# Kernel tuning notes

Hardware: AMD Instinct MI355X
Metric: run time of the kernel (lower is better)

## Reference

```python
"""Hybrid bidirectional encoder trunk (DEPTH layers) applied to two request groups with shared weights.
Inputs: x_prompt (BATCH, SEQ, D_MODEL), x_sample (DEC_BATCH, DEC_SEQ, D_MODEL), weights (stacked over layers).
Outputs: (y_prompt (BATCH, SEQ, D_MODEL), y_sample (DEC_BATCH, DEC_SEQ, D_MODEL)).
Layer: x += 1/2 SwiGLU(RMSNorm x); x += Wo[sum_b sigmoid(g_b) * P_b(branch_b)]; x += 1/2 SwiGLU(RMSNorm x).
Branches (one combined input projection): A dilated sliding-window attention mixture,
B windowed GQA with sink logit, C 2-D neighbourhood attention on a GRID_W-wide token grid.
"""
import jax, jax.numpy as jnp
from jax import lax
import numpy as np


D_MODEL = 2048
BATCH = 1
SEQ = 8192
DEPTH = 4
DEC_BATCH = 2
DEC_SEQ = 4096

HEAD_DIM = 128
DILATED_GROUPS = ((128, 1), (512, 4), (2048, 16))
A_HEADS_PER_GROUP = 4
A_HEADS = A_HEADS_PER_GROUP * len(DILATED_GROUPS)
A_OUT = A_HEADS_PER_GROUP * HEAD_DIM
B_Q_HEADS = 8
B_KV_HEADS = 2
B_HALF_WINDOW = 128
B_OUT = B_Q_HEADS * HEAD_DIM
C_HEADS = 8
C_OUT = C_HEADS * HEAD_DIM
GRID_W = 64
NA_ROWS = 8
NA_COLS = 16
T5_BUCKETS = 32
T5_MAX_DIST = 1024
T5_HEADS = A_HEADS + B_Q_HEADS
D_FF = 5632
N_BRANCHES = 3
EPS = 1e-6
NEG_INF = -1e30
IN_SPLITS = (A_HEADS * HEAD_DIM, A_HEADS * HEAD_DIM, A_HEADS * HEAD_DIM,
             B_Q_HEADS * HEAD_DIM, B_KV_HEADS * HEAD_DIM, B_KV_HEADS * HEAD_DIM,
             C_HEADS * HEAD_DIM, C_HEADS * HEAD_DIM, C_HEADS * HEAD_DIM,
             N_BRANCHES * D_MODEL)
D_IN = sum(IN_SPLITS)


def rms_norm(x, g):
    xf = x.astype(jnp.float32)
    y = xf * lax.rsqrt(jnp.mean(xf * xf, axis=-1, keepdims=True) + EPS)
    return (y * g.astype(jnp.float32)).astype(x.dtype)


def swiglu_ffn(x, g, w_in, w_out):
    h = rms_norm(x, g)
    gate, up = jnp.split(h @ w_in, 2, axis=-1)
    return (jax.nn.silu(gate) * up) @ w_out


def t5_bucket(rel):
    """Bidirectional T5 bucket of relative offset rel = key_pos - query_pos (numpy int array)."""
    nb = T5_BUCKETS // 2
    max_exact = nb // 2
    sign = (rel > 0).astype(np.int32) * nb
    n = np.abs(rel)
    large = max_exact + (np.log(np.maximum(n, 1) / max_exact) / np.log(T5_MAX_DIST / max_exact)
                         * (nb - max_exact)).astype(np.int32)
    large = np.minimum(large, nb - 1)
    return sign + np.where(n < max_exact, n, large)


def band_attn(q, k, v, hw, bias):
    """Banded attention |key - query| <= hw, computed in blocks of hw queries against 3 key blocks.
    q: (N, L, Hq, dh); k, v: (N, L, Hkv, dh); bias: (Hq, hw, 3hw).
    Returns unnormalised numerator (N, L, Hq, dh), row max (N, L, Hq), denominator (N, L, Hq)."""
    n, L, hq, dh = q.shape
    hkv = k.shape[2]
    rep = hq // hkv
    blk = hw
    nb = -(-L // blk)
    lp = nb * blk
    qb = jnp.pad(q, ((0, 0), (0, lp - L), (0, 0), (0, 0))).reshape(n, nb, blk, hkv, rep, dh)
    kv_pad = ((0, 0), (blk, lp - L + blk), (0, 0), (0, 0))
    idx = np.arange(nb)[:, None] * blk + np.arange(3 * blk)[None, :]
    kb = jnp.pad(k, kv_pad)[:, idx]
    vb = jnp.pad(v, kv_pad)[:, idx]
    qpos = np.arange(nb)[:, None] * blk + np.arange(blk)[None, :]
    kpos = idx - blk
    valid = ((np.abs(kpos[:, None, :] - qpos[:, :, None]) <= hw)
             & (kpos[:, None, :] >= 0) & (kpos[:, None, :] < L))
    s = jnp.einsum('nbqgrd,nbkgd->nbgrqk', qb, kb, preferred_element_type=jnp.float32) * (dh ** -0.5)
    s = s + bias.astype(jnp.float32).reshape(hkv, rep, blk, 3 * blk)
    s = jnp.where(valid[None, :, None, None], s, NEG_INF)
    m = jnp.max(s, axis=-1)
    p = jnp.exp(s - m[..., None])
    den = jnp.sum(p, axis=-1)
    num = jnp.einsum('nbgrqk,nbkgd->nbqgrd', p, vb.astype(jnp.float32))
    num = num.reshape(n, lp, hq, dh)[:, :L]
    m = m.transpose(0, 1, 4, 2, 3).reshape(n, lp, hq)[:, :L]
    den = den.transpose(0, 1, 4, 2, 3).reshape(n, lp, hq)[:, :L]
    return num, m, den


def to_residue(x, d):
    b, L = x.shape[:2]
    y = x.reshape((b, L // d, d) + x.shape[2:])
    return jnp.swapaxes(y, 1, 2).reshape((b * d, L // d) + x.shape[2:])


def from_residue(y, d, b):
    y = y.reshape((b, d) + y.shape[1:])
    return jnp.swapaxes(y, 1, 2).reshape((b, -1) + y.shape[3:])


def dilated_attn(q, k, v, rel_bias):
    """LongNet-style mixture of dilations. q, k, v: (B, L, A_HEADS, dh) -> (B, L, A_OUT)."""
    b, L = q.shape[:2]
    nums, ms, dens = [], [], []
    for g, (w, d) in enumerate(DILATED_GROUPS):
        hw = w // (2 * d)
        sl = slice(g * A_HEADS_PER_GROUP, (g + 1) * A_HEADS_PER_GROUP)
        qg, kg, vg = to_residue(q[:, :, sl], d), to_residue(k[:, :, sl], d), to_residue(v[:, :, sl], d)
        rel = (np.arange(3 * hw)[None, :] - hw - np.arange(hw)[:, None]) * d
        bias = rel_bias[t5_bucket(rel)][:, :, sl].transpose(2, 0, 1)
        num, m, den = band_attn(qg, kg, vg, hw, bias)
        nums.append(from_residue(num, d, b))
        ms.append(from_residue(m, d, b))
        dens.append(from_residue(den, d, b))
    m_all = jnp.max(jnp.stack(ms), axis=0)
    wts = [jnp.exp(mg - m_all) for mg in ms]
    numer = sum(wg[..., None] * ng for wg, ng in zip(wts, nums))
    denom = sum(wg * dg for wg, dg in zip(wts, dens))
    return (numer / denom[..., None]).reshape(b, L, A_OUT)


def window_sink_attn(q, k, v, sink, rel_bias):
    """Windowed GQA (+-B_HALF_WINDOW) with per-head sink logit. q: (B, L, 8, dh), k, v: (B, L, 2, dh)."""
    b, L = q.shape[:2]
    hw = B_HALF_WINDOW
    rel = np.arange(3 * hw)[None, :] - hw - np.arange(hw)[:, None]
    bias = rel_bias[t5_bucket(rel)][:, :, A_HEADS:].transpose(2, 0, 1)
    num, m, den = band_attn(q, k, v, hw, bias)
    s = sink.astype(jnp.float32)
    m2 = jnp.maximum(m, s)
    a = jnp.exp(m - m2)
    o = num * a[..., None] / (den * a + jnp.exp(s - m2))[..., None]
    return o.reshape(b, L, B_OUT)


def neighborhood_attn(q, k, v, rpb):
    """2-D neighbourhood attention on a (ROWS, GRID_W) grid, window min(NA_ROWS,ROWS) x NA_COLS clamped
    inside the grid; per-head 2-D relative bias rpb (H, 2*NA_ROWS-1, 2*NA_COLS-1). q,k,v: (B, L, H, dh)."""
    b, L, h, dh = q.shape
    rows = L // GRID_W
    kr = min(NA_ROWS, rows)
    kc = NA_COLS
    ncb = GRID_W // kc
    ck = 2 * kc
    r = np.arange(rows)
    rs = np.clip(r - kr // 2, 0, rows - kr)
    key_rows = rs[:, None] + np.arange(kr)[None, :]
    cbi = np.arange(ncb)
    cs = np.clip(cbi * kc - kc // 2, 0, GRID_W - ck)
    key_cols = cs[:, None] + np.arange(ck)[None, :]
    tok = (key_rows[:, None, :, None] * GRID_W + key_cols[None, :, None, :]).reshape(rows, ncb, kr * ck)
    kg = k[:, tok]
    vg = v[:, tok]
    qb = q.reshape(b, rows, ncb, kc, h, dh)
    qcol = cbi[:, None] * kc + np.arange(kc)[None, :]
    qstart = np.clip(qcol - kc // 2, 0, GRID_W - kc)
    colvalid = ((key_cols[:, None, :] >= qstart[:, :, None])
                & (key_cols[:, None, :] < qstart[:, :, None] + kc))
    mask = np.broadcast_to(colvalid[:, :, None, :], (ncb, kc, kr, ck)).reshape(ncb, kc, kr * ck)
    dr_idx = key_rows - r[:, None] + NA_ROWS - 1
    dc_idx = np.clip(key_cols[:, None, :] - qcol[:, :, None] + kc - 1, 0, 2 * kc - 2)
    bias = rpb[:, dr_idx[:, None, None, :, None], dc_idx[None, :, :, None, :]]
    bias = bias.reshape(h, rows, ncb, kc, kr * ck).transpose(1, 2, 0, 3, 4).astype(jnp.float32)
    s = jnp.einsum('brcqhd,brckhd->brchqk', qb, kg, preferred_element_type=jnp.float32) * (dh ** -0.5)
    s = jnp.where(mask[None, None, :, None], s + bias[None], NEG_INF)
    p = jax.nn.softmax(s, axis=-1)
    o = jnp.einsum('brchqk,brckhd->brcqhd', p, vg.astype(jnp.float32))
    return o.reshape(b, L, C_OUT)


def token_mixer(x, norm_g, w_in, qk_g, sink, rpb, rel_bias, w_ba, w_bb, w_bc, w_o):
    b, L, _ = x.shape
    h = rms_norm(x, norm_g)
    parts = jnp.split(h @ w_in, np.cumsum(IN_SPLITS)[:-1].tolist(), axis=-1)
    qa, ka, va, qb, kb, vb, qc, kc, vc = [t.reshape(b, L, -1, HEAD_DIM) for t in parts[:9]]
    qa, ka = rms_norm(qa, qk_g[0]), rms_norm(ka, qk_g[1])
    qb, kb = rms_norm(qb, qk_g[2]), rms_norm(kb, qk_g[3])
    qc, kc = rms_norm(qc, qk_g[4]), rms_norm(kc, qk_g[5])
    o_a = dilated_attn(qa, ka, va, rel_bias).astype(x.dtype)
    o_b = window_sink_attn(qb, kb, vb, sink, rel_bias).astype(x.dtype)
    o_c = neighborhood_attn(qc, kc, vc, rpb).astype(x.dtype)
    gates = jax.nn.sigmoid(parts[9].astype(jnp.float32)).astype(x.dtype).reshape(b, L, N_BRANCHES, D_MODEL)
    z = gates[:, :, 0] * (o_a @ w_ba) + gates[:, :, 1] * (o_b @ w_bb) + gates[:, :, 2] * (o_c @ w_bc)
    return z @ w_o


def run_trunk(x, rel_bias, ffn1_norm, ffn1_w_in, ffn1_w_out, mix_norm, w_in, qk_norm, sink, rpb,
              w_branch_a, w_branch_b, w_branch_c, w_out, ffn2_norm, ffn2_w_in, ffn2_w_out):
    for l in range(DEPTH):
        x = x + 0.5 * swiglu_ffn(x, ffn1_norm[l], ffn1_w_in[l], ffn1_w_out[l])
        x = x + token_mixer(x, mix_norm[l], w_in[l], qk_norm[l], sink[l], rpb[l], rel_bias,
                            w_branch_a[l], w_branch_b[l], w_branch_c[l], w_out[l])
        x = x + 0.5 * swiglu_ffn(x, ffn2_norm[l], ffn2_w_in[l], ffn2_w_out[l])
    return x


def setup_inputs(seed: int = 0) -> dict:
    key = jax.random.key(seed)
    ks = jax.random.split(key, 19)

    def nrm(k, shape, scale):
        return jax.random.normal(k, shape, jnp.float32) * scale

    return {
        "x_prompt": nrm(ks[0], (BATCH, SEQ, D_MODEL), 1.0),
        "x_sample": nrm(ks[1], (DEC_BATCH, DEC_SEQ, D_MODEL), 1.0),
        "rel_bias": nrm(ks[2], (T5_BUCKETS, T5_HEADS), 0.2),
        "ffn1_norm": 1.0 + nrm(ks[3], (DEPTH, D_MODEL), 0.05),
        "ffn1_w_in": nrm(ks[4], (DEPTH, D_MODEL, 2 * D_FF), D_MODEL ** -0.5),
        "ffn1_w_out": nrm(ks[5], (DEPTH, D_FF, D_MODEL), 0.5 * D_FF ** -0.5),
        "mix_norm": 1.0 + nrm(ks[6], (DEPTH, D_MODEL), 0.05),
        "w_in": nrm(ks[7], (DEPTH, D_MODEL, D_IN), D_MODEL ** -0.5),
        "qk_norm": 1.0 + nrm(ks[8], (DEPTH, 6, HEAD_DIM), 0.05),
        "sink": nrm(ks[9], (DEPTH, B_Q_HEADS), 0.5),
        "rpb": nrm(ks[10], (DEPTH, C_HEADS, 2 * NA_ROWS - 1, 2 * NA_COLS - 1), 0.2),
        "w_branch_a": nrm(ks[11], (DEPTH, A_OUT, D_MODEL), A_OUT ** -0.5),
        "w_branch_b": nrm(ks[12], (DEPTH, B_OUT, D_MODEL), B_OUT ** -0.5),
        "w_branch_c": nrm(ks[13], (DEPTH, C_OUT, D_MODEL), C_OUT ** -0.5),
        "w_out": nrm(ks[14], (DEPTH, D_MODEL, D_MODEL), 0.5 * D_MODEL ** -0.5),
        "ffn2_norm": 1.0 + nrm(ks[15], (DEPTH, D_MODEL), 0.05),
        "ffn2_w_in": nrm(ks[16], (DEPTH, D_MODEL, 2 * D_FF), D_MODEL ** -0.5),
        "ffn2_w_out": nrm(ks[17], (DEPTH, D_FF, D_MODEL), 0.5 * D_FF ** -0.5),
    }


def reference(x_prompt, x_sample, rel_bias, ffn1_norm, ffn1_w_in, ffn1_w_out, mix_norm, w_in, qk_norm,
              sink, rpb, w_branch_a, w_branch_b, w_branch_c, w_out, ffn2_norm, ffn2_w_in, ffn2_w_out):
    y_prompt = run_trunk(x_prompt, rel_bias, ffn1_norm, ffn1_w_in, ffn1_w_out, mix_norm, w_in, qk_norm,
                         sink, rpb, w_branch_a, w_branch_b, w_branch_c, w_out, ffn2_norm, ffn2_w_in,
                         ffn2_w_out)
    y_sample = run_trunk(x_sample, rel_bias, ffn1_norm, ffn1_w_in, ffn1_w_out, mix_norm, w_in, qk_norm,
                         sink, rpb, w_branch_a, w_branch_b, w_branch_c, w_out, ffn2_norm, ffn2_w_in,
                         ffn2_w_out)
    return (y_prompt, y_sample)
```

## Files before the change

kernel.hip:

```cpp
#include <hip/hip_runtime.h>
#include <cstdio>
#include <cstdint>

#ifndef ONE_LAUNCH
#define ONE_LAUNCH 1
#endif

#ifndef FAST_MASK
#define FAST_MASK 7
#endif
#ifndef NORM_ON_LOAD
#define NORM_ON_LOAD 0
#endif
typedef unsigned long long u64;
namespace pg8 {
#define PG8_LAS __attribute__((address_space(3)))
typedef unsigned short bf16_t;
typedef short bf16x8 __attribute__((ext_vector_type(8)));
typedef float f32x4 __attribute__((ext_vector_type(4)));
typedef unsigned u32x4 __attribute__((ext_vector_type(4)));
typedef unsigned u32x2 __attribute__((ext_vector_type(2)));
constexpr int BM = 256, BK = 64, HALF = 128, HTB = HALF * BK * 2, STAGE_BYTES = 8 * HTB, NXCD = 8, WGM = 8;

__host__ __device__ __forceinline__ int lds_byte(int r, int c) { const int st = (r >> 4) * 2 + (c >> 5), rr = r & 15, cc = c & 31, ob = rr * 64 + cc * 2; return st * 1024 + (ob ^ (((ob >> 9) & 1) << 5)); }
__host__ __device__ __forceinline__ void stage_rc(int b, int& R, int& C) { const int st = b / 1024, sb = b % 1024, swz = sb ^ (((sb >> 9) & 1) << 5); R = (st >> 1) * 16 + swz / 64; C = (st & 1) * 32 + (swz % 64) / 2; }
__host__ __device__ __forceinline__ int perm32(int rho) { const int n = rho >> 4, i = rho & 15; return 8 * (i >> 2) + 4 * n + (i & 3); }

struct Unit { int pm, pn; };
struct Gemm { const bf16_t* A; const bf16_t* Bt; int M, N, K; };

struct StaticOrder {
    int nM, nN, nwg, G, c;
    __host__ __device__ void init(int M, int N, int G_, int c_) { nM = M / BM; nN = N / BM; nwg = nM * nN; G = G_; c = c_; }
    __host__ __device__ bool next(int i, Unit& u) const {
        const long L = (long)i * G + c; if (L >= nwg) return false;
        int wgid = (int)L; { const int q = nwg / NXCD, r = nwg % NXCD, xcd = wgid % NXCD, off = wgid / NXCD; wgid = (xcd < r ? xcd * (q + 1) : r * (q + 1) + (xcd - r) * q) + off; }
        const int nig = WGM * nN, gid = wgid / nig, fm = gid * WGM, gsz = (nM - fm) < WGM ? (nM - fm) : WGM;
        u.pm = fm + ((wgid % nig) % gsz); u.pn = (wgid % nig) / gsz; return true;
    }
    __device__ __forceinline__ void a_ready(const Unit&) const {}
    __device__ __forceinline__ void done(const Unit&) const {}
};

__device__ __forceinline__ unsigned cvt_pk_bf16(float lo, float hi) { unsigned r; asm volatile("v_cvt_pk_bf16_f32 %0, %1, %2" : "=v"(r) : "v"(lo), "v"(hi)); return r; }
__device__ __forceinline__ float bf_lo(unsigned w) { return __uint_as_float(w << 16); }
__device__ __forceinline__ float bf_hi(unsigned w) { return __uint_as_float(w & 0xffff0000u); }

template <class Epi, class Sched, bool ALIGN_EPI = false, bool SP2 = false>
__device__ __forceinline__ void gemm_phase(PG8_LAS unsigned char* lds, const Gemm g, const Sched& S, const Epi& E, const int tid  ) {
    const int wid = __builtin_amdgcn_readfirstlane(tid >> 6), lane = tid & 63, wr = wid >> 2, wc = wid & 3, fr = lane & 15, fq = lane >> 4;
    const int K = g.K, nt = K / BK;
    unsigned voffA[2], voffB[2];
#pragma unroll
    for (int i = 0; i < 2; ++i) { int R, C; stage_rc(tid * 16 + i * 8192, R, C); const int Rb = Epi::PERM ? ((R & ~31) + perm32(R & 31)) : R;
        voffA[i] = (unsigned)(R * K + C) * 2u; voffB[i] = (unsigned)(Rb * K + C) * 2u; }
    const size_t kstep = (size_t)(BK * 2);
    const size_t hstep = (size_t)HALF * K * 2;
    const size_t tstep = 2 * hstep;
    const unsigned ldsw = (unsigned)wid * 1024u;
    const int aoff = lds_byte(wr * 64 + fr, fq * 8), boff = lds_byte(wc * 32 + fr, fq * 8);
#define PG8_SA(b, h) (((b) * 2 + (h)) * HTB)
#define PG8_SB(b, h) ((4 + (b) * 2 + (h)) * HTB)
#define PG8_STAGE(bufoff, gbase, voff) do { _Pragma("unroll") for (int _i = 0; _i < 2; ++_i) \
        __builtin_amdgcn_global_load_lds((const unsigned*)((const char*)(gbase) + (voff)[_i]), (PG8_LAS unsigned*)(lds + (bufoff) + ldsw + _i * 8192), 16, 0, 0); } while (0)
#define PG8_LDA(dst, b, h) do { _Pragma("unroll") for (int m = 0; m < 4; ++m) _Pragma("unroll") for (int k = 0; k < 2; ++k) dst[m][k] = *(const PG8_LAS bf16x8*)(lds + PG8_SA(b, h) + aoff + m * 2048 + k * 1024); } while (0)
#define PG8_LDB(dst, b, h) do { _Pragma("unroll") for (int n = 0; n < 2; ++n) _Pragma("unroll") for (int k = 0; k < 2; ++k) dst[n][k] = *(const PG8_LAS bf16x8*)(lds + PG8_SB(b, h) + boff + n * 2048 + k * 1024); } while (0)
#define PG8_MMA(ai, bj, At, Bt) do { __builtin_amdgcn_s_setprio(1); _Pragma("unroll") for (int m = 0; m < 4; ++m) _Pragma("unroll") for (int n = 0; n < 2; ++n) _Pragma("unroll") for (int k = 0; k < 2; ++k) \
        acc[ai][bj][m][n] = __builtin_amdgcn_mfma_f32_16x16x32_bf16(Bt[n][k], At[m][k], acc[ai][bj][m][n], 0, 0, 0); __builtin_amdgcn_s_setprio(0); } while (0)
#define PG8_WAIT_V(n) asm volatile("s_waitcnt vmcnt(" #n ")" ::: "memory")
#define PG8_WAIT_L(n) asm volatile("s_waitcnt lgkmcnt(" #n ")" ::: "memory")
#define PG8_BAR __builtin_amdgcn_s_barrier()
#define PG8_SCHED __builtin_amdgcn_sched_barrier(0)
    Unit cur, nxt; int ui = 0;
    if (!S.next(0, cur)) return;
    f32x4 acc[2][2][4][2];
#pragma unroll
    for (int a = 0; a < 2; ++a)
#pragma unroll
        for (int b = 0; b < 2; ++b)
#pragma unroll
            for (int m = 0; m < 4; ++m)
#pragma unroll
                for (int n = 0; n < 2; ++n) acc[a][b][m][n] = (f32x4){0.f, 0.f, 0.f, 0.f};
    bf16x8 At[4][2], B0[2][2], B1[2][2];
    const char* cA = (const char*)g.A + (size_t)cur.pm * tstep; const char* cB = (const char*)g.Bt + (size_t)cur.pn * tstep;
    S.a_ready(cur);
    if constexpr (SP2) {
        PG8_STAGE(PG8_SB(0, 0), cB, voffB); PG8_STAGE(PG8_SB(0, 1), cB + hstep, voffB); PG8_STAGE(PG8_SA(0, 0), cA, voffA); PG8_STAGE(PG8_SA(0, 1), cA + hstep, voffA);
        if (wr == 1) PG8_BAR;
        PG8_WAIT_V(2); PG8_BAR;
        PG8_STAGE(PG8_SB(1, 0), cB + kstep, voffB); PG8_STAGE(PG8_SA(1, 0), cA + kstep, voffA); PG8_STAGE(PG8_SB(1, 1), cB + hstep + kstep, voffB);
        PG8_WAIT_V(6); PG8_BAR;
    } else {
        PG8_STAGE(PG8_SB(0, 0), cB, voffB); PG8_STAGE(PG8_SA(0, 0), cA, voffA); PG8_STAGE(PG8_SB(0, 1), cB + hstep, voffB); PG8_STAGE(PG8_SA(0, 1), cA + hstep, voffA);
        if (wr == 1) PG8_BAR;
        PG8_WAIT_V(4); PG8_BAR;
        PG8_STAGE(PG8_SB(1, 0), cB + kstep, voffB); PG8_STAGE(PG8_SA(1, 0), cA + kstep, voffA); PG8_STAGE(PG8_SB(1, 1), cB + hstep + kstep, voffB);
        PG8_WAIT_V(6); PG8_BAR;
    }
    for (;;) {
        const bool has_next = S.next(ui + 1, nxt);
        const char* nA = has_next ? (const char*)g.A + (size_t)nxt.pm * tstep : cA; const char* nB = has_next ? (const char*)g.Bt + (size_t)nxt.pn * tstep : cB;
        for (int t = 0; t < nt; t += 2) {
            const bool last = (t == nt - 2);
            const char* a1 = cA + (size_t)(t + 1) * kstep;
            const char* a2 = last ? nA : cA + (size_t)(t + 2) * kstep; const char* b2 = last ? nB : cB + (size_t)(t + 2) * kstep;
            const char* a3 = a2 + kstep; const char* b3 = b2 + kstep;
            if (last && has_next) S.a_ready(nxt);
            if constexpr (Epi::MID) { if (t == Epi::MID_T0 || t == Epi::MID_T1) E.mid(acc, cur, t, wr, wc, fr, fq); }
            if constexpr (SP2) {
            PG8_LDB(B0, 0, 0); PG8_LDB(B1, 0, 1); PG8_SCHED; PG8_LDA(At, 0, 0); PG8_STAGE(PG8_SA(1, 1), a1 + hstep, voffA);
            PG8_WAIT_V(8); PG8_WAIT_L(0); PG8_BAR; PG8_MMA(0, 0, At, B0); PG8_MMA(0, 1, At, B1); PG8_BAR; PG8_SCHED;
            PG8_LDA(At, 0, 1); PG8_STAGE(PG8_SB(0, 0), b2, voffB); PG8_STAGE(PG8_SB(0, 1), b2 + hstep, voffB); PG8_STAGE(PG8_SA(0, 0), a2, voffA);
            PG8_WAIT_V(8); PG8_WAIT_L(0); PG8_BAR; PG8_MMA(1, 0, At, B0); PG8_MMA(1, 1, At, B1); PG8_BAR; PG8_SCHED;
            PG8_LDB(B0, 1, 0); PG8_LDB(B1, 1, 1); PG8_SCHED; PG8_LDA(At, 1, 0); PG8_STAGE(PG8_SA(0, 1), a2 + hstep, voffA);
            PG8_WAIT_V(8); PG8_WAIT_L(0); PG8_BAR; PG8_MMA(0, 0, At, B0); PG8_MMA(0, 1, At, B1); PG8_BAR; PG8_SCHED;
            PG8_LDA(At, 1, 1); PG8_STAGE(PG8_SB(1, 0), b3, voffB); PG8_STAGE(PG8_SB(1, 1), b3 + hstep, voffB); PG8_STAGE(PG8_SA(1, 0), a3, voffA);
            PG8_WAIT_V(8); PG8_WAIT_L(0); PG8_BAR; PG8_MMA(1, 0, At, B0); PG8_MMA(1, 1, At, B1); PG8_BAR; PG8_SCHED;
            } else {
            PG8_LDB(B0, 0, 0); PG8_SCHED; PG8_LDA(At, 0, 0); PG8_STAGE(PG8_SA(1, 1), a1 + hstep, voffA);
            PG8_WAIT_L(8); PG8_BAR; PG8_WAIT_L(0); PG8_MMA(0, 0, At, B0); PG8_BAR; PG8_SCHED;
            PG8_LDB(B1, 0, 1); PG8_STAGE(PG8_SB(0, 0), b2, voffB);
            PG8_BAR; PG8_WAIT_L(0); PG8_MMA(0, 1, At, B1); PG8_BAR;
            PG8_LDA(At, 0, 1); PG8_STAGE(PG8_SA(0, 0), a2, voffA);
            PG8_BAR; PG8_WAIT_L(0); PG8_MMA(1, 0, At, B0); PG8_BAR; PG8_SCHED;
            PG8_STAGE(PG8_SB(0, 1), b2 + hstep, voffB);
            PG8_WAIT_V(6); PG8_BAR; PG8_MMA(1, 1, At, B1); PG8_BAR;
            PG8_LDB(B0, 1, 0); PG8_SCHED; PG8_LDA(At, 1, 0); PG8_STAGE(PG8_SA(0, 1), a2 + hstep, voffA);
            PG8_WAIT_L(8); PG8_BAR; PG8_WAIT_L(0); PG8_MMA(0, 0, At, B0); PG8_BAR; PG8_SCHED;
            PG8_LDB(B1, 1, 1); PG8_STAGE(PG8_SB(1, 0), b3, voffB);
            PG8_BAR; PG8_WAIT_L(0); PG8_MMA(0, 1, At, B1); PG8_BAR;
            PG8_LDA(At, 1, 1); PG8_STAGE(PG8_SA(1, 0), a3, voffA);
            PG8_BAR; PG8_WAIT_L(0); PG8_MMA(1, 0, At, B0); PG8_BAR; PG8_SCHED;
            PG8_STAGE(PG8_SB(1, 1), b3 + hstep, voffB);
            PG8_WAIT_V(6); PG8_BAR; PG8_MMA(1, 1, At, B1); PG8_BAR;
            }
        }
        if constexpr (ALIGN_EPI) { if (wr == 0) PG8_BAR; }
        E(acc, cur, wr, wc, fr, fq); S.done(cur);
        if (!has_next) break;
#pragma unroll
        for (int a = 0; a < 2; ++a)
#pragma unroll
            for (int b = 0; b < 2; ++b)
#pragma unroll
                for (int m = 0; m < 4; ++m)
#pragma unroll
                    for (int n = 0; n < 2; ++n) acc[a][b][m][n] = (f32x4){0.f, 0.f, 0.f, 0.f};
        cur = nxt; cA = nA; cB = nB; ++ui;
        if constexpr (ALIGN_EPI) { if (wr == 1) PG8_BAR; }
    }
    PG8_WAIT_V(0);
    if constexpr (!ALIGN_EPI) { if (wr == 0) PG8_BAR; }
    PG8_BAR;
#undef PG8_SA
#undef PG8_SB
#undef PG8_STAGE
#undef PG8_LDA
#undef PG8_LDB
#undef PG8_MMA
#undef PG8_WAIT_V
#undef PG8_WAIT_L
#undef PG8_BAR
#undef PG8_SCHED
}
}

constexpr int M = 16384, D = 2048, FF = 5632, NIN = 15360, KBR = 2560, DEPTH = 4;
constexpr int NWAVES = 8;
constexpr float EPS = 1e-6f;
constexpr float SSQ_SCALE = 16777216.0f;
typedef unsigned short bf16;
typedef pg8::f32x4 f32x4;
typedef pg8::u32x4 u32x4;
typedef pg8::u32x2 u32x2;
#define LAS __attribute__((address_space(3)))

constexpr size_t MiB = 1u << 20;
constexpr size_t WS_CTL = 0, CTL_ZERO_BYTES = 4 * MiB;
constexpr size_t WS_RSQ = 1 * MiB;
constexpr size_t WS_W = 8 * MiB, W_LAYER = 210 * MiB;
constexpr size_t W_1A = 0, W_1B = 44 * MiB, W_IN = 66 * MiB, W_BR = 126 * MiB, W_O = 136 * MiB, W_2A = 144 * MiB, W_2B = 188 * MiB;
constexpr size_t WS_XB = 848 * MiB;
constexpr size_t WS_ACT = 912 * MiB;
constexpr size_t WS_QA = WS_ACT, WS_KA = WS_QA + 48 * MiB, WS_VA = WS_KA + 48 * MiB, WS_QB = WS_VA + 48 * MiB, WS_KB = WS_QB + 32 * MiB, WS_VB = WS_KB + 8 * MiB,
                 WS_QC = WS_VB + 8 * MiB, WS_KC = WS_QC + 32 * MiB, WS_VC = WS_KC + 32 * MiB, WS_G = WS_VC + 32 * MiB;
constexpr size_t WS_O = WS_ACT + 480 * MiB;
constexpr size_t WS_OAG = WS_O + 80 * MiB;
constexpr size_t WS_LSE = WS_OAG + 48 * MiB;
constexpr size_t WS_Z = WS_LSE + 1 * MiB;
constexpr size_t WS_END = WS_Z + 64 * MiB;
static_assert(WS_G + (size_t)M * 6144 * 2 == WS_O, "QKVG map");
static_assert(WS_W + 4 * W_LAYER == WS_XB, "weight map");
constexpr int CW_BAR = 4096;

constexpr int RING_BYTES = 131072, MISC_OFF = RING_BYTES + 320, LDS_BYTES = 147456;

#define XB_TMO      128
#define XB_XCNT(j)  (256  + 64 * (j))
#define XB_XSUB(j)  (1280 + 64 * (j))
#define XB_XGEN(j)  (2304 + 64 * (j))
#define XB_TOP      3328
#define XB_TOPGEN   3392
#define XCD_BAR_WORDS 3456
#define XB_SPIN_CAP (1u << 22)
__device__ __forceinline__ unsigned xb_ld(unsigned* p)              { return __hip_atomic_load(p, __ATOMIC_RELAXED, __HIP_MEMORY_SCOPE_AGENT); }
__device__ __forceinline__ unsigned xb_add(unsigned* p, unsigned v) { return __hip_atomic_fetch_add(p, v, __ATOMIC_RELAXED, __HIP_MEMORY_SCOPE_AGENT); }
__device__ __forceinline__ unsigned xb_xcc_id() { return (unsigned)__builtin_amdgcn_s_getreg((3 << 11) | 20) & 0xFu; }
#define XB_SPIN(cond, bar) do { unsigned _sp = 0; while (cond) { __builtin_amdgcn_s_sleep(1); \
    if ((++_sp & 255u) == 0u) { if (xb_ld(&(bar)[XB_TMO])) break; if (_sp > XB_SPIN_CAP) { atomicAdd(&(bar)[XB_TMO], 1u); break; } } } } while (0)
struct XcdBarrier { unsigned* bar; unsigned x; volatile LAS unsigned* st; };
__device__ __forceinline__ XcdBarrier xcd_barrier_post(unsigned* bar, volatile LAS unsigned* st, int tid) {
    XcdBarrier b; b.bar = bar; b.x = xb_xcc_id(); b.st = st;
    if (tid == 0) (void)xb_add(&bar[XB_XCNT(b.x)], 1u);
    return b;
}
__device__ __forceinline__ void xcd_barrier_complete(unsigned* bar, unsigned x, unsigned& nloc, unsigned& nx) {
    const unsigned G = gridDim.x * gridDim.y * gridDim.z;
    unsigned sum, cnt, mine, sp = 0u;
    for (;;) {
        sum = 0u; cnt = 0u; mine = 0u;
#pragma unroll
        for (unsigned j = 0; j < 16; ++j) { const unsigned c = xb_ld(&bar[XB_XCNT(j)]); sum += c; cnt += (c > 0u) ? 1u : 0u; mine = (j == x) ? c : mine; }
        if (sum == G) break;
        __builtin_amdgcn_s_sleep(1);
        if ((++sp & 255u) == 0u) { if (xb_ld(&bar[XB_TMO])) break; if (sp > XB_SPIN_CAP) { atomicAdd(&bar[XB_TMO], 1u); break; } }
    }
    nloc = mine > 0u ? mine : 1u; nx = cnt > 0u ? cnt : 1u;
}
__device__ __forceinline__ void xcd_barrier(const XcdBarrier& b, int tid) {
    asm volatile("s_waitcnt vmcnt(0)" ::: "memory");
    __syncthreads();
    if (tid == 0) {
        unsigned* bar = b.bar;
        __builtin_amdgcn_s_waitcnt(0);
        unsigned nloc = b.st[0], nx = b.st[1];
        if (nloc == 0u) { xcd_barrier_complete(bar, b.x, nloc, nx); b.st[0] = nloc; b.st[1] = nx; }
        const unsigned old = xb_add(&bar[XB_XSUB(b.x)], 1u);
        const unsigned gen = old / nloc;
        if (old + 1u == (gen + 1u) * nloc) {
            __builtin_amdgcn_fence(__ATOMIC_RELEASE, "agent");
            asm volatile("s_waitcnt vmcnt(0)" ::: "memory");
            const unsigned og = xb_add(&bar[XB_TOP], 1u);
            const unsigned tg = og / nx;
            if (og + 1u == (tg + 1u) * nx) xb_add(&bar[XB_TOPGEN], 1u);
            else XB_SPIN(xb_ld(&bar[XB_TOPGEN]) == tg, bar);
            __builtin_amdgcn_fence(__ATOMIC_ACQUIRE, "agent");
            xb_add(&bar[XB_XGEN(b.x)], 1u);
            asm volatile("s_waitcnt vmcnt(0)" ::: "memory");
        } else {
            XB_SPIN(xb_ld(&bar[XB_XGEN(b.x)]) == gen, bar);
            __builtin_amdgcn_fence(__ATOMIC_ACQUIRE, "agent");
            asm volatile("s_waitcnt vmcnt(0)" ::: "memory");
        }
    }
    __syncthreads();
}

#define LDS_WAIT() asm volatile("s_waitcnt lgkmcnt(0)" ::: "memory")
__device__ __forceinline__ unsigned f2bf(float f) { unsigned u = __builtin_bit_cast(unsigned, f); return (u + 0x7fffu + ((u >> 16) & 1u)) >> 16; }
__device__ __forceinline__ unsigned pk2(float lo, float hi) { return f2bf(lo) | (f2bf(hi) << 16); }
__device__ __forceinline__ float bf_lo(unsigned w) { return __uint_as_float(w << 16); }
__device__ __forceinline__ float bf_hi(unsigned w) { return __uint_as_float(w & 0xffff0000u); }
__device__ __forceinline__ float wave_sum(float v) {
#pragma unroll
    for (int o = 1; o < 64; o <<= 1) v += __shfl_xor(v, o);
    return v;
}
__device__ __forceinline__ float wave_max(float v) {
#pragma unroll
    for (int o = 1; o < 64; o <<= 1) v = fmaxf(v, __shfl_xor(v, o));
    return v;
}
__device__ __forceinline__ float rstd_row(const u64* rsq, int row) {
    const u64 v = rsq[row];
    return rsqrtf((float)v * (1.0f / (SSQ_SCALE * (float)D)) + EPS);
}
__device__ __forceinline__ float sigmoidf_(float x) { return 1.0f / (1.0f + __expf(-x)); }

struct EpiUp {
    static constexpr bool PERM = true, MID = false; static constexpr int MID_T0 = -1, MID_T1 = -1;
    bf16* act; const u64* rsq;
    __device__ __forceinline__ void mid(f32x4 (&)[2][2][4][2], const pg8::Unit&, int, int, int, int, int) const {}
    __device__ __forceinline__ void operator()(const f32x4 (&acc)[2][2][4][2], const pg8::Unit& u, int wr, int wc, int fr, int fq) const {
        const int row0 = u.pm * 256 + wr * 64 + fr, col0 = u.pn * 128 + wc * 32 + 8 * fq;
#pragma unroll
        for (int ai = 0; ai < 2; ++ai)
#pragma unroll
            for (int m = 0; m < 4; ++m) {
                const int row = row0 + ai * 128 + m * 16; const float rs = rstd_row(rsq, row);
                float o[8];
#pragma unroll
                for (int n = 0; n < 2; ++n)
#pragma unroll
                    for (int j = 0; j < 4; ++j) { const float gt = acc[ai][0][m][n][j] * rs, up = acc[ai][1][m][n][j] * rs; o[4 * n + j] = gt * sigmoidf_(gt) * up; }
                u32x4 w; w.x = pg8::cvt_pk_bf16(o[0], o[1]); w.y = pg8::cvt_pk_bf16(o[2], o[3]); w.z = pg8::cvt_pk_bf16(o[4], o[5]); w.w = pg8::cvt_pk_bf16(o[6], o[7]);
                *(u32x4*)(act + (size_t)row * FF + col0) = w;
            }
    }
};
template <int HALFSC> struct EpiRes {
    static constexpr bool PERM = true, MID = false; static constexpr int MID_T0 = -1, MID_T1 = -1;
    float* x; bf16* xb; u64* rsq_next;
    __device__ __forceinline__ void mid(f32x4 (&)[2][2][4][2], const pg8::Unit&, int, int, int, int, int) const {}
    __device__ __forceinline__ void operator()(const f32x4 (&acc)[2][2][4][2], const pg8::Unit& u, int wr, int wc, int fr, int fq) const {
        const float sc = HALFSC ? 0.5f : 1.0f;
        const int row0 = u.pm * 256 + wr * 64 + fr, col0 = u.pn * 256 + wc * 32 + 8 * fq;
#pragma unroll
        for (int ai = 0; ai < 2; ++ai)
#pragma unroll
            for (int m = 0; m < 4; ++m) {
                const int row = row0 + ai * 128 + m * 16; float ssq = 0.f;
#pragma unroll
                for (int bj = 0; bj < 2; ++bj) {
                    float* p = x + (size_t)row * D + col0 + bj * 128;
                    f32x4 a = *(const f32x4*)p, b = *(const f32x4*)(p + 4);
                    a = a + acc[ai][bj][m][0] * sc; b = b + acc[ai][bj][m][1] * sc;
                    *(f32x4*)p = a; *(f32x4*)(p + 4) = b;
                    ssq += (a[0] * a[0] + a[1] * a[1]) + (a[2] * a[2] + a[3] * a[3]) + (b[0] * b[0] + b[1] * b[1]) + (b[2] * b[2] + b[3] * b[3]);
                    u32x4 w; w.x = pg8::cvt_pk_bf16(a[0], a[1]); w.y = pg8::cvt_pk_bf16(a[2], a[3]); w.z = pg8::cvt_pk_bf16(b[0], b[1]); w.w = pg8::cvt_pk_bf16(b[2], b[3]);
                    *(u32x4*)(xb + (size_t)row * D + col0 + bj * 128) = w;
                }
                ssq += __shfl_xor(ssq, 16); ssq += __shfl_xor(ssq, 32);
                if (fq == 0) __hip_atomic_fetch_add(rsq_next + row, (u64)(ssq * SSQ_SCALE), __ATOMIC_RELAXED, __HIP_MEMORY_SCOPE_AGENT);
            }
    }
};
struct EpiIn {
    static constexpr bool PERM = true, MID = false; static constexpr int MID_T0 = -1, MID_T1 = -1;
    unsigned char* ws; const u64* rsq;
    __device__ __forceinline__ void mid(f32x4 (&)[2][2][4][2], const pg8::Unit&, int, int, int, int, int) const {}
    __device__ __forceinline__ void operator()(const f32x4 (&acc)[2][2][4][2], const pg8::Unit& u, int wr, int wc, int fr, int fq) const {
        const int c = u.pn; size_t off; int ldc, lc; bool gate = false;
        if (c < 6) { off = WS_QA; ldc = 1536; lc = c; } else if (c < 12) { off = WS_KA; ldc = 1536; lc = c - 6; } else if (c < 18) { off = WS_VA; ldc = 1536; lc = c - 12; }
        else if (c < 22) { off = WS_QB; ldc = 1024; lc = c - 18; } else if (c == 22) { off = WS_KB; ldc = 256; lc = 0; } else if (c == 23) { off = WS_VB; ldc = 256; lc = 0; }
        else if (c < 28) { off = WS_QC; ldc = 1024; lc = c - 24; } else if (c < 32) { off = WS_KC; ldc = 1024; lc = c - 28; } else if (c < 36) { off = WS_VC; ldc = 1024; lc = c - 32; }
        else { off = WS_G; ldc = 6144; lc = c - 36; gate = true; }
        bf16* dst = (bf16*)(ws + off);
        const int row0 = u.pm * 256 + wr * 64 + fr, col0 = lc * 256 + wc * 32 + 8 * fq;
#pragma unroll
        for (int ai = 0; ai < 2; ++ai)
#pragma unroll
            for (int m = 0; m < 4; ++m) {
                const int row = row0 + ai * 128 + m * 16; const float rs = rstd_row(rsq, row);
#pragma unroll
                for (int bj = 0; bj < 2; ++bj) {
                    f32x4 a = acc[ai][bj][m][0] * rs, b = acc[ai][bj][m][1] * rs;
                    if (gate) {
#pragma unroll
                        for (int j = 0; j < 4; ++j) { a[j] = fmaxf(sigmoidf_(a[j]), 1e-30f); b[j] = fmaxf(sigmoidf_(b[j]), 1e-30f); }
                    }
                    u32x4 w; w.x = pg8::cvt_pk_bf16(a[0], a[1]); w.y = pg8::cvt_pk_bf16(a[2], a[3]); w.z = pg8::cvt_pk_bf16(b[0], b[1]); w.w = pg8::cvt_pk_bf16(b[2], b[3]);
                    *(u32x4*)(dst + (size_t)row * ldc + col0 + bj * 128) = w;
                }
            }
    }
};
struct EpiBr {
    static constexpr bool PERM = true, MID = true; static constexpr int MID_T0 = 8, MID_T1 = 24;
    const bf16* G; bf16* z;
    __device__ __forceinline__ void mid(f32x4 (&acc)[2][2][4][2], const pg8::Unit& u, int t, int wr, int wc, int fr, int fq) const {
        const bf16* ga = G + (t == MID_T0 ? 0 : 2048);
        int frx = fr, fqx = fq; asm volatile("" : "+v"(frx), "+v"(fqx));
        const int row0 = u.pm * 256 + wr * 64 + frx, col0 = u.pn * 256 + wc * 32 + 8 * fqx;
#pragma unroll
        for (int ai = 0; ai < 2; ++ai)
#pragma unroll
            for (int m = 0; m < 4; ++m) {
                const int row = row0 + ai * 128 + m * 16;
#pragma unroll
                for (int bj = 0; bj < 2; ++bj) {
                    const bf16* p = ga + (size_t)row * 6144 + col0 + bj * 128;
                    const u32x4 na = *(const u32x4*)p, nb = *(const u32x4*)(p + 2048);
#pragma unroll
                    for (int j = 0; j < 2; ++j) {
                        acc[ai][bj][m][0][2 * j]     *= bf_lo(na[j]) / bf_lo(nb[j]);
                        acc[ai][bj][m][0][2 * j + 1] *= bf_hi(na[j]) / bf_hi(nb[j]);
                        acc[ai][bj][m][1][2 * j]     *= bf_lo(na[2 + j]) / bf_lo(nb[2 + j]);
                        acc[ai][bj][m][1][2 * j + 1] *= bf_hi(na[2 + j]) / bf_hi(nb[2 + j]);
                    }
                    asm volatile("" : "+v"(acc[ai][bj][m][0]), "+v"(acc[ai][bj][m][1]) :: "memory");
                }
            }
    }
    __device__ __forceinline__ void operator()(const f32x4 (&acc)[2][2][4][2], const pg8::Unit& u, int wr, int wc, int fr, int fq) const {
        const int row0 = u.pm * 256 + wr * 64 + fr, col0 = u.pn * 256 + wc * 32 + 8 * fq;
#pragma unroll
        for (int ai = 0; ai < 2; ++ai)
#pragma unroll
            for (int m = 0; m < 4; ++m) {
                const int row = row0 + ai * 128 + m * 16;
#pragma unroll
                for (int bj = 0; bj < 2; ++bj) {
                    const u32x4 ng = *(const u32x4*)(G + (size_t)row * 6144 + 4096 + col0 + bj * 128);
                    const f32x4 a = acc[ai][bj][m][0], b = acc[ai][bj][m][1];
                    u32x4 w; w.x = pg8::cvt_pk_bf16(a[0] * bf_lo(ng[0]), a[1] * bf_hi(ng[0])); w.y = pg8::cvt_pk_bf16(a[2] * bf_lo(ng[1]), a[3] * bf_hi(ng[1]));
                    w.z = pg8::cvt_pk_bf16(b[0] * bf_lo(ng[2]), b[1] * bf_hi(ng[2])); w.w = pg8::cvt_pk_bf16(b[2] * bf_lo(ng[3]), b[3] * bf_hi(ng[3]));
                    *(u32x4*)(z + (size_t)row * D + col0 + bj * 128) = w;
                }
            }
    }
};

__device__ __forceinline__ void cvt_item(const float* __restrict__ W, int N, const float* __restrict__ scale, bf16* dst, int dpitch, int dcol, int mode, int kb, int nb, LAS unsigned* T, int lane) {
    const int k0 = kb * 64, n0 = nb * 64, kpl = lane >> 4, n4 = (lane & 15) * 4;
    f32x4 r0[8], r1[8];
#pragma unroll
    for (int i = 0; i < 8; ++i) { const int k = k0 + 2 * (4 * i + kpl); r0[i] = *(const f32x4*)(W + (size_t)k * N + n0 + n4); r1[i] = *(const f32x4*)(W + (size_t)(k + 1) * N + n0 + n4); }
#pragma unroll
    for (int i = 0; i < 8; ++i) { const int kp = 4 * i + kpl, k = k0 + 2 * kp; const float s0 = scale ? scale[k] : 1.f, s1 = scale ? scale[k + 1] : 1.f;
#pragma unroll
        for (int j = 0; j < 4; ++j) T[(n4 + j) * 33 + kp] = pk2(r0[i][j] * s0, r1[i][j] * s1); }
    LDS_WAIT(); asm volatile("" ::: "memory");
    const int q = lane & 7;
#pragma unroll
    for (int i = 0; i < 8; ++i) { const int n = 8 * i + (lane >> 3); const LAS unsigned* s = T + n * 33 + 4 * q;
        u32x4 o; o.x = s[0]; o.y = s[1]; o.z = s[2]; o.w = s[3];
        const int c = n0 + n; int drow = c;
        if (mode == 1) { drow = (c < FF) ? (256 * (c >> 7) + (c & 127)) : (256 * ((c - FF) >> 7) + 128 + ((c - FF) & 127)); }
        *(u32x4*)(dst + (size_t)drow * dpitch + dcol + k0 + 8 * q) = o; }
    LDS_WAIT(); asm volatile("" ::: "memory");
}

struct Args { const float* in[18]; float* out; unsigned char* ws; int ph_lo, ph_hi; };
typedef const __attribute__((address_space(4))) Args* KArgs;

__device__ __forceinline__ void prologue(KArgs a, LAS unsigned char* lds, int gw, int NGW, int wave, int lane) {
    LAS unsigned* T = (LAS unsigned*)(lds + wave * 16384);
    constexpr int I0 = 32 * 176, I1 = 88 * 32, I2 = 32 * 240, I3 = 8 * 32, I4 = 16 * 32, I5 = 16 * 32, I6 = 32 * 32, PER = 2 * I0 + 2 * I1 + I2 + I3 + I4 + I5 + I6;
    for (int it = gw; it < DEPTH * PER; it += NGW) {
        const int l = it / PER; int r = it % PER; unsigned char* wl = a->ws + WS_W + (size_t)l * W_LAYER;
        if (r < I0) { cvt_item(a->in[4] + (size_t)l * D * 2 * FF, 2 * FF, a->in[3] + l * D, (bf16*)(wl + W_1A), D, 0, 1, r / 176, r % 176, T, lane); continue; } r -= I0;
        if (r < I1) { cvt_item(a->in[5] + (size_t)l * FF * D, D, nullptr, (bf16*)(wl + W_1B), FF, 0, 0, r / 32, r % 32, T, lane); continue; } r -= I1;
        if (r < I2) { cvt_item(a->in[7] + (size_t)l * D * NIN, NIN, a->in[6] + l * D, (bf16*)(wl + W_IN), D, 0, 0, r / 240, r % 240, T, lane); continue; } r -= I2;
        if (r < I3) { cvt_item(a->in[11] + (size_t)l * 512 * D, D, nullptr, (bf16*)(wl + W_BR), KBR, 0, 0, r / 32, r % 32, T, lane); continue; } r -= I3;
        if (r < I4) { cvt_item(a->in[12] + (size_t)l * 1024 * D, D, nullptr, (bf16*)(wl + W_BR), KBR, 512, 0, r / 32, r % 32, T, lane); continue; } r -= I4;
        if (r < I5) { cvt_item(a->in[13] + (size_t)l * 1024 * D, D, nullptr, (bf16*)(wl + W_BR), KBR, 1536, 0, r / 32, r % 32, T, lane); continue; } r -= I5;
        if (r < I6) { cvt_item(a->in[14] + (size_t)l * D * D, D, nullptr, (bf16*)(wl + W_O), D, 0, 0, r / 32, r % 32, T, lane); continue; } r -= I6;
        if (r < I0) { cvt_item(a->in[16] + (size_t)l * D * 2 * FF, 2 * FF, a->in[15] + l * D, (bf16*)(wl + W_2A), D, 0, 1, r / 176, r % 176, T, lane); continue; } r -= I0;
        cvt_item(a->in[17] + (size_t)l * FF * D, D, nullptr, (bf16*)(wl + W_2B), FF, 0, 0, r / 32, r % 32, T, lane);
    }
    u64* rsq0 = (u64*)(a->ws + WS_RSQ); bf16* xb = (bf16*)(a->ws + WS_XB);
    for (int row = gw; row < M; row += NGW) {
        const float* src = row < 8192 ? a->in[0] + (size_t)row * D : a->in[1] + (size_t)(row - 8192) * D;
        f32x4 v[8]; float s = 0.f;
#pragma unroll
        for (int j = 0; j < 8; ++j) { v[j] = *(const f32x4*)(src + 256 * j + 4 * lane); s += (v[j][0] * v[j][0] + v[j][1] * v[j][1]) + (v[j][2] * v[j][2] + v[j][3] * v[j][3]); }
#pragma unroll
        for (int j = 0; j < 8; ++j) { *(f32x4*)(a->out + (size_t)row * D + 256 * j + 4 * lane) = v[j];
            u32x2 w; w.x = pk2(v[j][0], v[j][1]); w.y = pk2(v[j][2], v[j][3]); *(u32x2*)(xb + (size_t)row * D + 256 * j + 4 * lane) = w; }
        s = wave_sum(s);
        if (lane == 0) rsq0[row] = (u64)(s * SSQ_SCALE);
    }
}

__device__ __forceinline__ int t5_bucket_dev(int rel) {
    const int n = rel < 0 ? -rel : rel; int b;
    if (n < 8) b = n; else b = 8 + (n >= 15) + (n >= 27) + (n >= 50) + (n >= 91) + (n >= 166) + (n >= 305) + (n >= 559);
    return b + (rel > 0 ? 16 : 0);
}
__device__ __forceinline__ void seq_of(int row, int& base, int& L) { if (row < 8192) { base = 0; L = 8192; } else if (row < 12288) { base = 8192; L = 4096; } else { base = 12288; L = 4096; } }

__device__ __forceinline__ void qknorm_phase(unsigned char* ws, const float* qk_norm, int l, int gw, int NGW, int lane) {
    const float* qkg = qk_norm + (size_t)l * 6 * 128;
    for (int it = gw; it < M * 50; it += NGW) {
        const int row = it / 50, s = it % 50; size_t off; int ldc, h, gi;
        if (s < 12) { off = WS_QA; ldc = 1536; h = s; gi = 0; } else if (s < 24) { off = WS_KA; ldc = 1536; h = s - 12; gi = 1; }
        else if (s < 32) { off = WS_QB; ldc = 1024; h = s - 24; gi = 2; } else if (s < 34) { off = WS_KB; ldc = 256; h = s - 32; gi = 3; }
        else if (s < 42) { off = WS_QC; ldc = 1024; h = s - 34; gi = 4; } else { off = WS_KC; ldc = 1024; h = s - 42; gi = 5; }
        unsigned* p = (unsigned*)((bf16*)(ws + off) + (size_t)row * ldc + h * 128) + lane;
        const unsigned w = *p; const float v0 = bf_lo(w), v1 = bf_hi(w);
        const float ss = wave_sum(v0 * v0 + v1 * v1);
        const float r = rsqrtf(ss * (1.0f / 128.0f) + EPS);
        *p = pk2(v0 * r * qkg[gi * 128 + 2 * lane], v1 * r * qkg[gi * 128 + 2 * lane + 1]);
    }
}

__device__ __forceinline__ void attn_naive_phase(unsigned char* ws, const float* relb, const float* sink_all, const float* rpb_all, int l, LAS unsigned char* lds, int gw, int NGW, int wave, int lane) {
    LAS unsigned char* tab = lds + 8192;
    for (int n = wave * 64 + lane; n <= 1024; n += NWAVES * 64) tab[n] = (unsigned char)t5_bucket_dev(-n);
    __syncthreads();
    LAS float* pl = (LAS float*)(lds + wave * 16384); LAS int* tl = (LAS int*)(lds + wave * 16384 + 2048);
    const float* sink = sink_all + l * 8; const float* rpb = rpb_all + (size_t)l * 8 * 15 * 31;
    for (int it = gw; it < 28 * M; it += NGW) {
        const int h28 = it / M, row = it % M; int base, L; seq_of(row, base, L); const int t = row - base;
        if ((FAST_MASK >> (h28 < 12 ? 0 : (h28 < 20 ? 1 : 2))) & 1) continue;
        const bf16 *Q, *Kp, *Vp; int ldq, ldk, qoff, koff, nslots, type, g = 0, hh = 0, d = 1;
        if (h28 < 12) { type = 0; g = h28 >> 2; hh = h28 & 3; d = (g == 0) ? 1 : (g == 1 ? 4 : 16); Q = (const bf16*)(ws + WS_QA); Kp = (const bf16*)(ws + WS_KA); Vp = (const bf16*)(ws + WS_VA); ldq = 1536; ldk = 1536; qoff = h28 * 128; koff = h28 * 128; nslots = 129; }
        else if (h28 < 20) { type = 1; hh = h28 - 12; Q = (const bf16*)(ws + WS_QB); Kp = (const bf16*)(ws + WS_KB); Vp = (const bf16*)(ws + WS_VB); ldq = 1024; ldk = 256; qoff = hh * 128; koff = (hh >> 2) * 128; nslots = 257; }
        else { type = 2; hh = h28 - 20; Q = (const bf16*)(ws + WS_QC); Kp = (const bf16*)(ws + WS_KC); Vp = (const bf16*)(ws + WS_VC); ldq = 1024; ldk = 1024; qoff = hh * 128; koff = hh * 128; nslots = 128; }
        const int rows = L >> 6, r = t >> 6, c = t & 63; int rs = r - 4; rs = rs < 0 ? 0 : (rs > rows - 8 ? rows - 8 : rs); int qs = c - 8; qs = qs < 0 ? 0 : (qs > 48 ? 48 : qs);
        const bf16* qp = Q + (size_t)row * ldq + qoff;
        float mx = -1e30f;
#pragma unroll 1
        for (int j = lane; j < nslots; j += 64) {
            bool valid = true; int tk = t; float bias = 0.f;
            if (type == 0) { const int rel = (j - 64) * d; tk = t + rel; valid = tk >= 0 && tk < L; const int n = rel < 0 ? -rel : rel; bias = relb[((int)tab[n] + (rel > 0 ? 16 : 0)) * 20 + h28]; }
            else if (type == 1) { const int rel = j - 128; tk = t + rel; valid = tk >= 0 && tk < L; const int n = rel < 0 ? -rel : rel; bias = relb[((int)tab[n] + (rel > 0 ? 16 : 0)) * 20 + 12 + hh]; }
            else { const int kr = rs + (j >> 4), kc = qs + (j & 15); tk = kr * 64 + kc; bias = rpb[(hh * 15 + (kr - r + 7)) * 31 + (kc - c + 15)]; }
            if (!valid) tk = t;
            float dot = 0.f; const bf16* kp = Kp + (size_t)(base + tk) * ldk + koff;
#pragma unroll 4
            for (int ch = 0; ch < 16; ++ch) { const u32x4 kv = *(const u32x4*)(kp + 8 * ch); const u32x4 qv = *(const u32x4*)(qp + 8 * ch);
#pragma unroll
                for (int e = 0; e < 4; ++e) dot += bf_lo(qv[e]) * bf_lo(kv[e]) + bf_hi(qv[e]) * bf_hi(kv[e]); }
            const float sc = valid ? dot * 0.08838834764831845f + bias : -1e30f;
            mx = fmaxf(mx, sc);
            pl[j] = sc; tl[j] = tk;
        }
        mx = wave_max(mx);
        if (type == 1) mx = fmaxf(mx, sink[hh]);
        float den = 0.f;
#pragma unroll 1
        for (int j = lane; j < nslots; j += 64) { const float sc = pl[j]; const float p = (sc > -1e29f) ? __expf(sc - mx) : 0.f; den += p; pl[j] = p; }
        den = wave_sum(den);
        if (type == 1) den += __expf(sink[hh] - mx);
        LDS_WAIT(); asm volatile("" ::: "memory");
        float o0 = 0.f, o1 = 0.f;
#pragma unroll 4
        for (int j = 0; j < nslots; ++j) { const float p = pl[j]; const int tk = tl[j];
            const unsigned w = *(const unsigned*)(Vp + (size_t)(base + tk) * ldk + koff + 2 * lane); o0 += p * bf_lo(w); o1 += p * bf_hi(w); }
        const float inv = 1.0f / den; o0 *= inv; o1 *= inv;
        if (type == 0) { *(unsigned*)((bf16*)(ws + WS_OAG) + ((size_t)g * M + row) * 512 + hh * 128 + 2 * lane) = pk2(o0, o1);
            if (lane == 0) ((float*)(ws + WS_LSE))[((size_t)g * M + row) * 4 + hh] = mx + __logf(den); }
        else { *(unsigned*)((bf16*)(ws + WS_O) + (size_t)row * KBR + (type == 1 ? 512 : 1536) + hh * 128 + 2 * lane) = pk2(o0, o1); }
        LDS_WAIT(); asm volatile("" ::: "memory");
    }
}
__device__ __forceinline__ void combine_phase(unsigned char* ws, int gw, int NGW, int lane) {
    const float* lse = (const float*)(ws + WS_LSE); const bf16* oag = (const bf16*)(ws + WS_OAG); bf16* O = (bf16*)(ws + WS_O);
    for (int it = gw; it < M * 4; it += NGW) {
        const int row = it >> 2, hh = it & 3;
        const float l0 = lse[((size_t)0 * M + row) * 4 + hh], l1 = lse[((size_t)1 * M + row) * 4 + hh], l2 = lse[((size_t)2 * M + row) * 4 + hh];
        const float mx = fmaxf(l0, fmaxf(l1, l2)); float w0 = __expf(l0 - mx), w1 = __expf(l1 - mx), w2 = __expf(l2 - mx); const float inv = 1.0f / (w0 + w1 + w2); w0 *= inv; w1 *= inv; w2 *= inv;
        const unsigned a0 = *(const unsigned*)(oag + ((size_t)0 * M + row) * 512 + hh * 128 + 2 * lane), a1 = *(const unsigned*)(oag + ((size_t)1 * M + row) * 512 + hh * 128 + 2 * lane), a2 = *(const unsigned*)(oag + ((size_t)2 * M + row) * 512 + hh * 128 + 2 * lane);
        *(unsigned*)(O + (size_t)row * KBR + hh * 128 + 2 * lane) = pk2(w0 * bf_lo(a0) + w1 * bf_lo(a1) + w2 * bf_lo(a2), w0 * bf_hi(a0) + w1 * bf_hi(a1) + w2 * bf_hi(a2));
    }
}

__device__ __forceinline__ int vcu_of() { const int G = gridDim.x, bx = blockIdx.x; return (G % 8 == 0) ? (bx % 8) * (G / 8) + bx / 8 : bx; }
__device__ __forceinline__ int tid_of(int wave_s) { int t = wave_s * 64 + (int)__builtin_amdgcn_mbcnt_hi(~0u, __builtin_amdgcn_mbcnt_lo(~0u, 0u)); asm volatile("" : "+v"(t)); return t; }
typedef short v4i16_t __attribute__((ext_vector_type(4)));
typedef pg8::bf16x8 bf16x8;
constexpr int AT_TAB_OFF = RING_BYTES + 512;
constexpr int AT_BIAS_OFF = RING_BYTES + 2048;
static_assert(AT_BIAS_OFF + 1152 * 4 <= LDS_BYTES, "attention LDS map");
__device__ __forceinline__ unsigned off_b(unsigned row, unsigned ch) { return 256u * row + 16u * (ch ^ (((row & 3u) << 2) | ((row >> 2) & 3u))); }
__device__ __forceinline__ int clampi(int v, int lo, int hi) { return v < lo ? lo : (v > hi ? hi : v); }

struct TokLin { int base, pos0, d, r, lim; __device__ __forceinline__ bool operator()(int s, int& row) const { const int p = pos0 + s; row = base + p * d + r; return p >= 0 && p < lim; } };
struct TokGrid { int base, rlo, cs; __device__ __forceinline__ bool operator()(int s, int& row) const { row = base + (rlo + (s >> 5)) * 64 + cs + (s & 31); return true; } };

template <int NPASS, bool NORM, class TokF>
__device__ __forceinline__ void stage_slots(LAS unsigned char* lds, const bf16* P, int ld, int npass, const float* gain, int tid, const TokF tokf) {
    const int ch = tid & 15, sl = tid >> 4;
    u32x4 v[NPASS];
#pragma unroll
    for (int i = 0; i < NPASS; ++i) { v[i] = (u32x4){0u, 0u, 0u, 0u}; if (i < npass) { int row; const bool ok = tokf(sl + 32 * i, row); row = ok ? row : tokf.base;
            const u32x4 t = *(const u32x4*)(P + (size_t)row * ld + 8 * ch); v[i].x = ok ? t.x : 0u; v[i].y = ok ? t.y : 0u; v[i].z = ok ? t.z : 0u; v[i].w = ok ? t.w : 0u; } }
    float gn[8];
    if (NORM) { const f32x4 a = *(const f32x4*)(gain + 8 * ch), b = *(const f32x4*)(gain + 8 * ch + 4); gn[0] = a[0]; gn[1] = a[1]; gn[2] = a[2]; gn[3] = a[3]; gn[4] = b[0]; gn[5] = b[1]; gn[6] = b[2]; gn[7] = b[3]; }
#pragma unroll
    for (int i = 0; i < NPASS; ++i) if (i < npass) {
        u32x4 w = v[i];
        if (NORM) {
            float f[8]; float ss = 0.f;
#pragma unroll
            for (int e = 0; e < 4; ++e) { f[2 * e] = bf_lo(w[e]); f[2 * e + 1] = bf_hi(w[e]); ss += f[2 * e] * f[2 * e] + f[2 * e + 1] * f[2 * e + 1]; }
            ss += __shfl_xor(ss, 1); ss += __shfl_xor(ss, 2); ss += __shfl_xor(ss, 4); ss += __shfl_xor(ss, 8);
            const float rs = rsqrtf(ss * (1.0f / 128.0f) + EPS);
#pragma unroll
            for (int e = 0; e < 4; ++e) w[e] = pg8::cvt_pk_bf16(f[2 * e] * rs * gn[2 * e], f[2 * e + 1] * rs * gn[2 * e + 1]);
        }
        *(LAS u32x4*)(lds + off_b((unsigned)(sl + 32 * i), (unsigned)ch)) = w;
    }
}
template <bool NORM>
__device__ __forceinline__ void load_qfrags(const bf16* qrow, const float* gq, int g4, bf16x8 (&qf)[4]) {
    u32x4 raw[4];
#pragma unroll
    for (int ks = 0; ks < 4; ++ks) raw[ks] = *(const u32x4*)(qrow + 32 * ks + 8 * g4);
    if (NORM) {
        float ss = 0.f;
#pragma unroll
        for (int ks = 0; ks < 4; ++ks)
#pragma unroll
            for (int e = 0; e < 4; ++e) { const float a = bf_lo(raw[ks][e]), b = bf_hi(raw[ks][e]); ss += a * a + b * b; }
        ss += __shfl_xor(ss, 16); ss += __shfl_xor(ss, 32);
        const float rs = rsqrtf(ss * (1.0f / 128.0f) + EPS);
#pragma unroll
        for (int ks = 0; ks < 4; ++ks) { const f32x4 ga = *(const f32x4*)(gq + 32 * ks + 8 * g4), gb = *(const f32x4*)(gq + 32 * ks + 8 * g4 + 4);
            raw[ks][0] = pg8::cvt_pk_bf16(bf_lo(raw[ks][0]) * rs * ga[0], bf_hi(raw[ks][0]) * rs * ga[1]); raw[ks][1] = pg8::cvt_pk_bf16(bf_lo(raw[ks][1]) * rs * ga[2], bf_hi(raw[ks][1]) * rs * ga[3]);
            raw[ks][2] = pg8::cvt_pk_bf16(bf_lo(raw[ks][2]) * rs * gb[0], bf_hi(raw[ks][2]) * rs * gb[1]); raw[ks][3] = pg8::cvt_pk_bf16(bf_lo(raw[ks][3]) * rs * gb[2], bf_hi(raw[ks][3]) * rs * gb[3]); }
    }
#pragma unroll
    for (int ks = 0; ks < 4; ++ks) qf[ks] = __builtin_bit_cast(bf16x8, raw[ks]);
}
template <int NT>
__device__ __forceinline__ void st_tiles(LAS unsigned char* lds, int slot0, const bf16x8 (&qf)[4], int lane, f32x4 (&S)[NT]) {
    const unsigned i = lane & 15, g4 = lane >> 4;
    unsigned ko[4];
#pragma unroll
    for (int ks = 0; ks < 4; ++ks) ko[ks] = off_b(i, 4u * ks + g4);
    LAS unsigned char* base = lds + 256 * slot0;
#pragma unroll
    for (int kk = 0; kk < NT; ++kk) {
        f32x4 acc = (f32x4){0.f, 0.f, 0.f, 0.f};
#pragma unroll
        for (int ks = 0; ks < 4; ++ks) { const bf16x8 a = *(const LAS bf16x8*)(base + 4096 * kk + ko[ks]); acc = __builtin_amdgcn_mfma_f32_16x16x32_bf16(a, qf[ks], acc, 0, 0, 0); }
        S[kk] = acc;
    }
}
template <int NT>
__device__ __forceinline__ void softmax_pack(f32x4 (&S)[NT], float extra, bf16x8 (&P)[(NT + 1) / 2], float& inv_l, float& lse) {
    float m = extra;
#pragma unroll
    for (int kk = 0; kk < NT; ++kk) m = fmaxf(m, fmaxf(fmaxf(S[kk][0], S[kk][1]), fmaxf(S[kk][2], S[kk][3])));
    m = fmaxf(m, __shfl_xor(m, 16)); m = fmaxf(m, __shfl_xor(m, 32));
    float l = 0.f;
#pragma unroll
    for (int kk = 0; kk < NT; ++kk)
#pragma unroll
        for (int r = 0; r < 4; ++r) { const float p = __expf(S[kk][r] - m); S[kk][r] = p; l += p; }
    l += __shfl_xor(l, 16); l += __shfl_xor(l, 32);
    l += __expf(extra - m);
    inv_l = 1.0f / l; lse = m + __logf(l);
#pragma unroll
    for (int s = 0; s < (NT + 1) / 2; ++s) {
        u32x4 w; w.x = pg8::cvt_pk_bf16(S[2 * s][0], S[2 * s][1]); w.y = pg8::cvt_pk_bf16(S[2 * s][2], S[2 * s][3]);
        if (2 * s + 1 < NT) { w.z = pg8::cvt_pk_bf16(S[2 * s + 1][0], S[2 * s + 1][1]); w.w = pg8::cvt_pk_bf16(S[2 * s + 1][2], S[2 * s + 1][3]); } else { w.z = 0u; w.w = 0u; }
        P[s] = __builtin_bit_cast(bf16x8, w);
    }
}
template <int NT>
__device__ __forceinline__ void pv_tile(LAS unsigned char* lds, int slot0, const bf16x8 (&P)[(NT + 1) / 2], int lane, f32x4 (&O)[8]) {
    const unsigned g4 = lane >> 4, qq = (lane & 15) >> 2, p = lane & 3, rl = 4 * g4 + qq;
    unsigned vo[8];
#pragma unroll
    for (int c = 0; c < 8; ++c) vo[c] = off_b(rl, 2u * c + (p >> 1)) + 8u * (p & 1);
    LAS unsigned char* base = lds + 256 * slot0;
#pragma unroll
    for (int c = 0; c < 8; ++c) O[c] = (f32x4){0.f, 0.f, 0.f, 0.f};
#pragma unroll
    for (int s = 0; s < (NT + 1) / 2; ++s) {
        const int t0 = 2 * s, t1 = (2 * s + 1 < NT) ? 2 * s + 1 : NT - 1;
#pragma unroll
        for (int c = 0; c < 8; ++c) {
            const v4i16_t lo = __builtin_amdgcn_ds_read_tr16_b64_v4i16((LAS v4i16_t*)(base + 4096 * t0 + vo[c]));
            const v4i16_t hi = __builtin_amdgcn_ds_read_tr16_b64_v4i16((LAS v4i16_t*)(base + 4096 * t1 + vo[c]));
            const bf16x8 a = __builtin_shufflevector(lo, hi, 0, 1, 2, 3, 4, 5, 6, 7);
            O[c] = __builtin_amdgcn_mfma_f32_16x16x32_bf16(a, P[s], O[c], 0, 0, 0);
        }
    }
}
__device__ __forceinline__ void store_o(bf16* orow, const f32x4 (&O)[8], float inv_l, int g4) {
#pragma unroll
    for (int c = 0; c < 8; ++c) { u32x2 w; w.x = pg8::cvt_pk_bf16(O[c][0] * inv_l, O[c][1] * inv_l); w.y = pg8::cvt_pk_bf16(O[c][2] * inv_l, O[c][3] * inv_l); *(u32x2*)(orow + 16 * c + 4 * g4) = w; }
}

constexpr float QK_SCALE = 0.08838834764831845f;
constexpr int NU_A = 1536, NU_B = 512, NU_C = 1024;

__device__ __forceinline__ void attn_unit_A(unsigned char* ws, const float* relb, const float* qkg, LAS unsigned char* lds, int u, int wave_s) {
    const int tid = tid_of(wave_s);
    const int lane = tid & 63, wave = __builtin_amdgcn_readfirstlane(tid >> 6), q = lane & 15, g4 = lane >> 4;
    const int part = u >= 768, uu = part ? u - 768 : u, head12 = uu >> 6; int rem = uu & 63;
    const int g = head12 >> 2, hh = head12 & 3, d = (g == 0) ? 1 : (g == 1 ? 4 : 16);
    int base = 0, L = 8192, nbq = 64 / d;
    if (part) { const int seq = rem >> 5; rem &= 31; base = 8192 + 4096 * seq; L = 4096; nbq = 32 / d; }
    const int r = rem / nbq, qb = rem % nbq, Ls = L / d, pos0 = 128 * qb - 64;
    LAS float* bv = (LAS float*)(lds + AT_BIAS_OFF); LAS unsigned char* tab = lds + AT_TAB_OFF;
    if (tid < 160) { const int dl = tid - 80; float b = 0.f; if (dl >= -64 && dl <= 64) { const int rel = dl * d, n = rel < 0 ? -rel : rel; b = relb[((int)tab[n] + (rel > 0 ? 16 : 0)) * 20 + head12]; } bv[tid] = b; }
    const TokLin tokf{base, pos0, d, r, Ls};
    stage_slots<8, NORM_ON_LOAD != 0>(lds, (const bf16*)(ws + WS_KA) + head12 * 128, 1536, 8, qkg + 128, tid, tokf);
    __syncthreads();
    const int qrow = base + (128 * qb + 16 * wave + q) * d + r;
    bf16x8 qf[4]; load_qfrags<NORM_ON_LOAD != 0>((const bf16*)(ws + WS_QA) + (size_t)qrow * 1536 + head12 * 128, qkg, g4, qf);
    f32x4 S[9]; st_tiles<9>(lds, 16 * wave, qf, lane, S);
    const LAS float* bvq = bv + (4 * g4 - q + 16);
#pragma unroll
    for (int kk = 0; kk < 9; ++kk)
#pragma unroll
        for (int rr = 0; rr < 4; ++rr) {
            const int delta = 16 * kk + 4 * g4 + rr - q - 64, p = pos0 + 16 * (wave + kk) + 4 * g4 + rr;
            const bool ok = delta >= -64 && delta <= 64 && p >= 0 && p < Ls;
            S[kk][rr] = ok ? S[kk][rr] * QK_SCALE + bvq[16 * kk + rr] : -1e30f;
        }
    bf16x8 P[5]; float inv_l, lse; softmax_pack<9>(S, -1e30f, P, inv_l, lse);
    __syncthreads();
    stage_slots<8, false>(lds, (const bf16*)(ws + WS_VA) + head12 * 128, 1536, 8, nullptr, tid, tokf);
    __syncthreads();
    f32x4 O[8]; pv_tile<9>(lds, 16 * wave, P, lane, O);
    store_o((bf16*)(ws + WS_OAG) + ((size_t)g * M + qrow) * 512 + hh * 128, O, inv_l, g4);
    if (g4 == 0) ((float*)(ws + WS_LSE))[((size_t)g * M + qrow) * 4 + hh] = lse;
    __syncthreads();
}
__device__ __forceinline__ void attn_unit_B(unsigned char* ws, const float* relb, const float* qkg, const float* sinkl, LAS unsigned char* lds, int u, int wave_s) {
    const int tid = tid_of(wave_s);
    const int lane = tid & 63, wave = __builtin_amdgcn_readfirstlane(tid >> 6), q = lane & 15, g4 = lane >> 4;
    const int part = u >= 256, uu = part ? u - 256 : u, kvh = uu >> 7; const int rem = uu & 127;
    int base = 0, L = 8192, qb = rem;
    if (part) { const int seq = rem >> 6; qb = rem & 63; base = 8192 + 4096 * seq; L = 4096; }
    const int pos0 = 64 * qb - 128, hl = wave & 3, hq = 4 * kvh + hl;
    LAS float* bv = (LAS float*)(lds + AT_BIAS_OFF); LAS unsigned char* tab = lds + AT_TAB_OFF;
    for (int e = tid; e < 1152; e += NWAVES * 64) { const int h = e / 288, dl = e % 288 - 144; float b = 0.f; if (dl >= -128 && dl <= 128) { const int n = dl < 0 ? -dl : dl; b = relb[((int)tab[n] + (dl > 0 ? 16 : 0)) * 20 + 12 + 4 * kvh + h]; } bv[e] = b; }
    const TokLin tokf{base, pos0, 1, 0, L};
    stage_slots<10, NORM_ON_LOAD != 0>(lds, (const bf16*)(ws + WS_KB) + kvh * 128, 256, 10, qkg + 3 * 128, tid, tokf);
    __syncthreads();
    bf16x8 P[2][9]; float inv_l[2]; const float snk = sinkl[hq];
#pragma unroll
    for (int tt = 0; tt < 2; ++tt) {
        const int tq = 2 * (wave >> 2) + tt, qrow = base + 64 * qb + 16 * tq + q;
        bf16x8 qf[4]; load_qfrags<NORM_ON_LOAD != 0>((const bf16*)(ws + WS_QB) + (size_t)qrow * 1024 + hq * 128, qkg + 2 * 128, g4, qf);
        f32x4 S[17]; st_tiles<17>(lds, 16 * tq, qf, lane, S);
        const LAS float* bvq = bv + hl * 288 + (4 * g4 - q + 16);
#pragma unroll
        for (int kk = 0; kk < 17; ++kk)
#pragma unroll
            for (int rr = 0; rr < 4; ++rr) {
                const int delta = 16 * kk + 4 * g4 + rr - q - 128, p = pos0 + 16 * (tq + kk) + 4 * g4 + rr;
                const bool ok = delta >= -128 && delta <= 128 && p >= 0 && p < L;
                S[kk][rr] = ok ? S[kk][rr] * QK_SCALE + bvq[16 * kk + rr] : -1e30f;
            }
        float lse; softmax_pack<17>(S, snk, P[tt], inv_l[tt], lse);
    }
    __syncthreads();
    stage_slots<10, false>(lds, (const bf16*)(ws + WS_VB) + kvh * 128, 256, 10, nullptr, tid, tokf);
    __syncthreads();
#pragma unroll
    for (int tt = 0; tt < 2; ++tt) {
        const int tq = 2 * (wave >> 2) + tt, qrow = base + 64 * qb + 16 * tq + q;
        f32x4 O[8]; pv_tile<17>(lds, 16 * tq, P[tt], lane, O);
        store_o((bf16*)(ws + WS_O) + (size_t)qrow * KBR + 512 + hq * 128, O, inv_l[tt], g4);
    }
    __syncthreads();
}
__device__ __forceinline__ void attn_unit_C(unsigned char* ws, const float* qkg, const float* rpbl, LAS unsigned char* lds, int u, int wave_s) {
    const int tid = tid_of(wave_s);
    const int lane = tid & 63, wave = __builtin_amdgcn_readfirstlane(tid >> 6), q = lane & 15, g4 = lane >> 4;
    const int part = u >= 512, uu = part ? u - 512 : u, h = uu >> 6; int rem = uu & 63;
    int base = 0, rows = 128, cb = rem >> 4, rb = rem & 15;
    if (part) { const int seq = rem >> 5; rem &= 31; base = 8192 + 4096 * seq; rows = 64; cb = rem >> 3; rb = rem & 7; }
    const int r0 = 8 * rb, rlo = clampi(r0 - 4, 0, rows - 8), rhi = clampi(r0 + 3, 0, rows - 8) + 7, nrows = rhi - rlo + 1, cs = clampi(16 * cb - 8, 0, 32);
    LAS float* bv = (LAS float*)(lds + AT_BIAS_OFF);
    if (tid < 465) bv[tid] = rpbl[h * 465 + tid];
    const TokGrid tokf{base, rlo, cs};
    stage_slots<15, NORM_ON_LOAD != 0>(lds, (const bf16*)(ws + WS_KC) + h * 128, 1024, nrows, qkg + 5 * 128, tid, tokf);
    __syncthreads();
    const int r = r0 + wave, rsw = clampi(r - 4, 0, rows - 8), c = 16 * cb + q, qs = clampi(c - 8, 0, 48), qrow = base + r * 64 + c;
    bf16x8 qf[4]; load_qfrags<NORM_ON_LOAD != 0>((const bf16*)(ws + WS_QC) + (size_t)qrow * 1024 + h * 128, qkg + 4 * 128, g4, qf);
    f32x4 S[16]; st_tiles<16>(lds, 32 * (rsw - rlo), qf, lane, S);
#pragma unroll
    for (int kk = 0; kk < 16; ++kk)
#pragma unroll
        for (int rr = 0; rr < 4; ++rr) {
            const int kc = cs + 16 * (kk & 1) + 4 * g4 + rr, dr = rsw + (kk >> 1) - r, dc = kc - c;
            const bool ok = kc >= qs && kc < qs + 16;
            S[kk][rr] = ok ? S[kk][rr] * QK_SCALE + bv[(dr + 7) * 31 + clampi(dc + 15, 0, 30)] : -1e30f;
        }
    bf16x8 P[8]; float inv_l, lse; softmax_pack<16>(S, -1e30f, P, inv_l, lse);
    __syncthreads();
    stage_slots<15, false>(lds, (const bf16*)(ws + WS_VC) + h * 128, 1024, nrows, nullptr, tid, tokf);
    __syncthreads();
    f32x4 O[8]; pv_tile<16>(lds, 32 * (rsw - rlo), P, lane, O);
    store_o((bf16*)(ws + WS_O) + (size_t)qrow * KBR + 1536 + h * 128, O, inv_l, g4);
    __syncthreads();
}
__device__ __forceinline__ void attn_fast_phase(unsigned char* ws, const float* relb, const float* qk_norm, const float* sink_all, const float* rpb_all, int l, LAS unsigned char* lds, int wave_s) {
    LAS unsigned char* tab = lds + AT_TAB_OFF;
    for (int n = tid_of(wave_s); n <= 1024; n += NWAVES * 64) tab[n] = (unsigned char)t5_bucket_dev(-n);
    __syncthreads();
    const float* qkg = qk_norm + (size_t)l * 6 * 128; const float* sinkl = sink_all + l * 8; const float* rpbl = rpb_all + (size_t)l * 8 * 465;
    const int G = gridDim.x, vcu = vcu_of();
    if (FAST_MASK & 1) { const int per = (NU_A + G - 1) / G; for (int u = vcu * per; u < (vcu + 1) * per && u < NU_A; ++u) attn_unit_A(ws, relb, qkg, lds, u, wave_s); }
    if (FAST_MASK & 2) { const int per = (NU_B + G - 1) / G; for (int u = vcu * per; u < (vcu + 1) * per && u < NU_B; ++u) attn_unit_B(ws, relb, qkg, sinkl, lds, u, wave_s); }
    if (FAST_MASK & 4) { const int per = (NU_C + G - 1) / G; for (int u = vcu * per; u < (vcu + 1) * per && u < NU_C; ++u) attn_unit_C(ws, qkg, rpbl, lds, u, wave_s); }
}

constexpr int NP = 10;
enum { PH_UP1 = 0, PH_DN1, PH_IN, PH_QKN, PH_ATT, PH_CMB, PH_BR, PH_OUT, PH_UP2, PH_DN2 };
constexpr int NPH = 1 + DEPTH * NP;

__device__ __forceinline__ KArgs kargs() { u64 p = (u64)__builtin_amdgcn_kernarg_segment_ptr(); asm volatile("" : "+s"(p)); return (KArgs)p; }

__global__ void __launch_bounds__(NWAVES * 64, 2) fwd(Args args) {
    extern __shared__ __attribute__((aligned(16))) unsigned char lds_raw[];
    LAS unsigned char* lds = (LAS unsigned char*)lds_raw;
    const int wave_s = __builtin_amdgcn_readfirstlane((int)threadIdx.x >> 6);
#define OTID() tid_of(wave_s)
    { const int tid = OTID(); for (int u = tid; u < (LDS_BYTES - RING_BYTES) / 4; u += NWAVES * 64) ((LAS unsigned*)(lds + RING_BYTES))[u] = 0u; }
    __syncthreads();
    if (ONE_LAUNCH) (void)xcd_barrier_post((unsigned*)(kargs()->ws + WS_CTL) + CW_BAR, (volatile LAS unsigned*)(lds + MISC_OFF) + 8, OTID());
    const int lo = args.ph_lo, hi = args.ph_hi;
#define IN(k) (lo <= (k) && (k) < hi)
#define SEAM(k) do { if (ONE_LAUNCH && IN(k) && IN((k) + 1)) { XcdBarrier b_; b_.bar = (unsigned*)(kargs()->ws + WS_CTL) + CW_BAR; b_.x = xb_xcc_id(); b_.st = (volatile LAS unsigned*)(lds + MISC_OFF) + 8; xcd_barrier(b_, OTID()); } } while (0)
#define TIDS() const int tid = OTID(), lane = tid & 63, wave = __builtin_amdgcn_readfirstlane(tid >> 6); const int gw = vcu_of() * NWAVES + wave, NGW = (int)gridDim.x * NWAVES; (void)lane; (void)gw; (void)NGW

    if (IN(0)) { KArgs ka = kargs(); TIDS(); prologue(ka, lds, gw, NGW, wave, lane); __syncthreads(); }
    SEAM(0);
    for (int l = 0; l < DEPTH; ++l) {
        const int g0 = 1 + l * NP;
        if (IN(g0 + PH_UP1)) {
            KArgs ka = kargs(); unsigned char* ws = ka->ws; unsigned char* wl = ws + WS_W + (size_t)l * W_LAYER;
            pg8::Gemm g{(const bf16*)(ws + WS_XB), (const bf16*)(wl + W_1A), M, 2 * FF, D}; pg8::StaticOrder S; S.init(M, 2 * FF, (int)gridDim.x, (int)blockIdx.x);
            EpiUp E{(bf16*)(ws + WS_ACT), (const u64*)(ws + WS_RSQ) + (size_t)(3 * l + 0) * M};
            pg8::gemm_phase<EpiUp, pg8::StaticOrder, true, true>(lds, g, S, E, OTID());
        }
        SEAM(g0 + PH_UP1);
        if (IN(g0 + PH_DN1)) {
            KArgs ka = kargs(); unsigned char* ws = ka->ws; unsigned char* wl = ws + WS_W + (size_t)l * W_LAYER;
            pg8::Gemm g{(const bf16*)(ws + WS_ACT), (const bf16*)(wl + W_1B), M, D, FF}; pg8::StaticOrder S; S.init(M, D, (int)gridDim.x, (int)blockIdx.x);
            EpiRes<1> E{ka->out, (bf16*)(ws + WS_XB), (u64*)(ws + WS_RSQ) + (size_t)(3 * l + 1) * M};
            pg8::gemm_phase<EpiRes<1>, pg8::StaticOrder, true, true>(lds, g, S, E, OTID());
        }
        SEAM(g0 + PH_DN1);
        if (IN(g0 + PH_IN)) {
            KArgs ka = kargs(); unsigned char* ws = ka->ws; unsigned char* wl = ws + WS_W + (size_t)l * W_LAYER;
            pg8::Gemm g{(const bf16*)(ws + WS_XB), (const bf16*)(wl + W_IN), M, NIN, D}; pg8::StaticOrder S; S.init(M, NIN, (int)gridDim.x, (int)blockIdx.x);
            EpiIn E{ws, (const u64*)(ws + WS_RSQ) + (size_t)(3 * l + 1) * M};
            pg8::gemm_phase<EpiIn, pg8::StaticOrder, true, true>(lds, g, S, E, OTID());
        }
        SEAM(g0 + PH_IN);
        if (!NORM_ON_LOAD && IN(g0 + PH_QKN)) { KArgs ka = kargs(); TIDS(); qknorm_phase(ka->ws, ka->in[8], l, gw, NGW, lane); }
        SEAM(g0 + PH_QKN);
        if (IN(g0 + PH_ATT)) {
            if (FAST_MASK != 0) { KArgs ka = kargs(); attn_fast_phase(ka->ws, ka->in[2], ka->in[8], ka->in[9], ka->in[10], l, lds, wave_s); __syncthreads(); }
            if (FAST_MASK != 7) { KArgs ka = kargs(); TIDS(); attn_naive_phase(ka->ws, ka->in[2], ka->in[9], ka->in[10], l, lds, gw, NGW, wave, lane); __syncthreads(); }
        }
        SEAM(g0 + PH_ATT);
        if (IN(g0 + PH_CMB)) { KArgs ka = kargs(); TIDS(); combine_phase(ka->ws, gw, NGW, lane); }
        SEAM(g0 + PH_CMB);
        if (IN(g0 + PH_BR)) {
            KArgs ka = kargs(); unsigned char* ws = ka->ws; unsigned char* wl = ws + WS_W + (size_t)l * W_LAYER;
            pg8::Gemm g{(const bf16*)(ws + WS_O), (const bf16*)(wl + W_BR), M, D, KBR}; pg8::StaticOrder S; S.init(M, D, (int)gridDim.x, (int)blockIdx.x);
            EpiBr E{(const bf16*)(ws + WS_G), (bf16*)(ws + WS_Z)};
            pg8::gemm_phase<EpiBr, pg8::StaticOrder, true, true>(lds, g, S, E, OTID());
        }
        SEAM(g0 + PH_BR);
        if (IN(g0 + PH_OUT)) {
            KArgs ka = kargs(); unsigned char* ws = ka->ws; unsigned char* wl = ws + WS_W + (size_t)l * W_LAYER;
            pg8::Gemm g{(const bf16*)(ws + WS_Z), (const bf16*)(wl + W_O), M, D, D}; pg8::StaticOrder S; S.init(M, D, (int)gridDim.x, (int)blockIdx.x);
            EpiRes<0> E{ka->out, (bf16*)(ws + WS_XB), (u64*)(ws + WS_RSQ) + (size_t)(3 * l + 2) * M};
            pg8::gemm_phase<EpiRes<0>, pg8::StaticOrder, true, true>(lds, g, S, E, OTID());
        }
        SEAM(g0 + PH_OUT);
        if (IN(g0 + PH_UP2)) {
            KArgs ka = kargs(); unsigned char* ws = ka->ws; unsigned char* wl = ws + WS_W + (size_t)l * W_LAYER;
            pg8::Gemm g{(const bf16*)(ws + WS_XB), (const bf16*)(wl + W_2A), M, 2 * FF, D}; pg8::StaticOrder S; S.init(M, 2 * FF, (int)gridDim.x, (int)blockIdx.x);
            EpiUp E{(bf16*)(ws + WS_ACT), (const u64*)(ws + WS_RSQ) + (size_t)(3 * l + 2) * M};
            pg8::gemm_phase<EpiUp, pg8::StaticOrder, true, true>(lds, g, S, E, OTID());
        }
        SEAM(g0 + PH_UP2);
        if (IN(g0 + PH_DN2)) {
            KArgs ka = kargs(); unsigned char* ws = ka->ws; unsigned char* wl = ws + WS_W + (size_t)l * W_LAYER;
            pg8::Gemm g{(const bf16*)(ws + WS_ACT), (const bf16*)(wl + W_2B), M, D, FF}; pg8::StaticOrder S; S.init(M, D, (int)gridDim.x, (int)blockIdx.x);
            EpiRes<1> E{ka->out, (bf16*)(ws + WS_XB), (u64*)(ws + WS_RSQ) + (size_t)(3 * l + 3) * M};
            pg8::gemm_phase<EpiRes<1>, pg8::StaticOrder, true, true>(lds, g, S, E, OTID());
        }
        SEAM(g0 + PH_DN2);
    }
#undef IN
#undef SEAM
#undef TIDS
#undef OTID
}

extern "C" void kernel_launch(void* const* d_in, const int* in_sizes, int n_in, void* d_out, int out_size, void* d_ws, size_t ws_size, hipStream_t stream) {
    static int grid = 0;
    if (grid == 0) {
        if (n_in != 18 || out_size != M * D || ws_size < WS_END) { fprintf(stderr, "kernel_launch: unexpected problem (n_in %d, out %d, ws %zu, need %zu); nothing launched\n", n_in, out_size, ws_size, (size_t)WS_END); grid = -1; return; }
        int dev = 0, cus = 0, per_cu = 0;
        if (hipGetDevice(&dev) != hipSuccess || hipDeviceGetAttribute(&cus, hipDeviceAttributeMultiprocessorCount, dev) != hipSuccess) { grid = -1; return; }
        if (hipFuncSetAttribute((const void*)fwd, hipFuncAttributeMaxDynamicSharedMemorySize, LDS_BYTES) != hipSuccess) { fprintf(stderr, "kernel_launch: hipFuncSetAttribute failed\n"); grid = -1; return; }
        if (hipOccupancyMaxActiveBlocksPerMultiprocessor(&per_cu, (const void*)fwd, NWAVES * 64, LDS_BYTES) != hipSuccess || per_cu < 1) { fprintf(stderr, "kernel_launch: occupancy query says %d\n", per_cu); }
        (void)hipGetLastError();
        grid = cus;
    }
    if (grid < 0) return;
    (void)hipMemsetAsync((char*)d_ws + WS_CTL, 0, CTL_ZERO_BYTES, stream);
    Args a{};
    for (int i = 0; i < 18; ++i) a.in[i] = (const float*)d_in[i];
    a.out = (float*)d_out; a.ws = (unsigned char*)d_ws;
    if (ONE_LAUNCH) { a.ph_lo = 0; a.ph_hi = NPH; hipLaunchKernelGGL(fwd, dim3(grid), dim3(NWAVES * 64), LDS_BYTES, stream, a); }
    else for (int p = 0; p < NPH; ++p) { a.ph_lo = p; a.ph_hi = p + 1; hipLaunchKernelGGL(fwd, dim3(grid), dim3(NWAVES * 64), LDS_BYTES, stream, a); }
}
```

Before: 15.31 ms.

## Fuse QK RMS-norm into input-projection GEMM epilogue and add probe hooks

Moves the per-head QK RMS-norm into the input-projection GEMM epilogue. Each 256-column tile holds two 128-wide heads, so the row sum of squares is reduced across the four column waves through LDS, and the separate qknorm phase and its grid barrier are skipped. The residual epilogue now loads its inputs up front, and the sigmoid uses a hardware reciprocal. It also adds off-by-default probe hooks (duplicate phases, null epilogues, blocked layouts, split schedules) for timing experiments. The cost is an extra LDS round trip and a barrier inside the epilogue, and the fused path must not collide with other LDS use.

```diff
diff --git a/kernel.hip b/kernel.hip
--- a/kernel.hip
+++ b/kernel.hip
@@ -2,12 +2,24 @@
 #include <cstdio>
 #include <cstdint>
 
+#ifndef PROBE_DUP
+#define PROBE_DUP 0
+#endif
 #ifndef ONE_LAUNCH
 #define ONE_LAUNCH 1
 #endif
 
 #ifndef FAST_MASK
 #define FAST_MASK 7
+#endif
+#ifndef GEMM_ALIGN
+#define GEMM_ALIGN true
+#endif
+#ifndef GEMM_SP2
+#define GEMM_SP2 true
+#endif
+#ifndef QKN_IN_EPI
+#define QKN_IN_EPI 1
 #endif
 #ifndef NORM_ON_LOAD
 #define NORM_ON_LOAD 0
@@ -27,13 +39,14 @@
 __host__ __device__ __forceinline__ int perm32(int rho) { const int n = rho >> 4, i = rho & 15; return 8 * (i >> 2) + 4 * n + (i & 3); }
 
 struct Unit { int pm, pn; };
-struct Gemm { const bf16_t* A; const bf16_t* Bt; int M, N, K; };
+struct Gemm { const bf16_t* A; const bf16_t* Bt; int M, N, K; bool ablk = false, bblk = false; };
 
 struct StaticOrder {
-    int nM, nN, nwg, G, c;
+    int nM, nN, nwg, G, c, r0 = 0, r1 = 1 << 30;
     __host__ __device__ void init(int M, int N, int G_, int c_) { nM = M / BM; nN = N / BM; nwg = nM * nN; G = G_; c = c_; }
     __host__ __device__ bool next(int i, Unit& u) const {
-        const long L = (long)i * G + c; if (L >= nwg) return false;
+        if (i + r0 >= r1) return false;
+        const long L = (long)(i + r0) * G + c; if (L >= nwg) return false;
         int wgid = (int)L; { const int q = nwg / NXCD, r = nwg % NXCD, xcd = wgid % NXCD, off = wgid / NXCD; wgid = (xcd < r ? xcd * (q + 1) : r * (q + 1) + (xcd - r) * q) + off; }
         const int nig = WGM * nN, gid = wgid / nig, fm = gid * WGM, gsz = (nM - fm) < WGM ? (nM - fm) : WGM;
         u.pm = fm + ((wgid % nig) % gsz); u.pn = (wgid % nig) / gsz; return true;
@@ -53,10 +66,10 @@
     unsigned voffA[2], voffB[2];
 #pragma unroll
     for (int i = 0; i < 2; ++i) { int R, C; stage_rc(tid * 16 + i * 8192, R, C); const int Rb = Epi::PERM ? ((R & ~31) + perm32(R & 31)) : R;
-        voffA[i] = (unsigned)(R * K + C) * 2u; voffB[i] = (unsigned)(Rb * K + C) * 2u; }
-    const size_t kstep = (size_t)(BK * 2);
-    const size_t hstep = (size_t)HALF * K * 2;
-    const size_t tstep = 2 * hstep;
+        voffA[i] = (unsigned)(R * (g.ablk ? BK : K) + C) * 2u; voffB[i] = (unsigned)(Rb * (g.bblk ? BK : K) + C) * 2u; }
+    const size_t kstepA = g.ablk ? (size_t)(BM * BK * 2) : (size_t)(BK * 2), kstepB = g.bblk ? (size_t)(BM * BK * 2) : (size_t)(BK * 2);
+    const size_t hstepA = g.ablk ? (size_t)(HALF * BK * 2) : (size_t)HALF * K * 2, hstepB = g.bblk ? (size_t)(HALF * BK * 2) : (size_t)HALF * K * 2;
+    const size_t tstepA = (size_t)BM * K * 2, tstepB = (size_t)BM * K * 2;
     const unsigned ldsw = (unsigned)wid * 1024u;
     const int aoff = lds_byte(wr * 64 + fr, fq * 8), boff = lds_byte(wc * 32 + fr, fq * 8);
 #define PG8_SA(b, h) (((b) * 2 + (h)) * HTB)
@@ -83,56 +96,56 @@
 #pragma unroll
                 for (int n = 0; n < 2; ++n) acc[a][b][m][n] = (f32x4){0.f, 0.f, 0.f, 0.f};
     bf16x8 At[4][2], B0[2][2], B1[2][2];
-    const char* cA = (const char*)g.A + (size_t)cur.pm * tstep; const char* cB = (const char*)g.Bt + (size_t)cur.pn * tstep;
+    const char* cA = (const char*)g.A + (size_t)cur.pm * tstepA; const char* cB = (const char*)g.Bt + (size_t)cur.pn * tstepB;
     S.a_ready(cur);
     if constexpr (SP2) {
-        PG8_STAGE(PG8_SB(0, 0), cB, voffB); PG8_STAGE(PG8_SB(0, 1), cB + hstep, voffB); PG8_STAGE(PG8_SA(0, 0), cA, voffA); PG8_STAGE(PG8_SA(0, 1), cA + hstep, voffA);
+        PG8_STAGE(PG8_SB(0, 0), cB, voffB); PG8_STAGE(PG8_SB(0, 1), cB + hstepB, voffB); PG8_STAGE(PG8_SA(0, 0), cA, voffA); PG8_STAGE(PG8_SA(0, 1), cA + hstepA, voffA);
         if (wr == 1) PG8_BAR;
         PG8_WAIT_V(2); PG8_BAR;
-        PG8_STAGE(PG8_SB(1, 0), cB + kstep, voffB); PG8_STAGE(PG8_SA(1, 0), cA + kstep, voffA); PG8_STAGE(PG8_SB(1, 1), cB + hstep + kstep, voffB);
+        PG8_STAGE(PG8_SB(1, 0), cB + kstepB, voffB); PG8_STAGE(PG8_SA(1, 0), cA + kstepA, voffA); PG8_STAGE(PG8_SB(1, 1), cB + hstepB + kstepB, voffB);
         PG8_WAIT_V(6); PG8_BAR;
     } else {
-        PG8_STAGE(PG8_SB(0, 0), cB, voffB); PG8_STAGE(PG8_SA(0, 0), cA, voffA); PG8_STAGE(PG8_SB(0, 1), cB + hstep, voffB); PG8_STAGE(PG8_SA(0, 1), cA + hstep, voffA);
+        PG8_STAGE(PG8_SB(0, 0), cB, voffB); PG8_STAGE(PG8_SA(0, 0), cA, voffA); PG8_STAGE(PG8_SB(0, 1), cB + hstepB, voffB); PG8_STAGE(PG8_SA(0, 1), cA + hstepA, voffA);
         if (wr == 1) PG8_BAR;
         PG8_WAIT_V(4); PG8_BAR;
-        PG8_STAGE(PG8_SB(1, 0), cB + kstep, voffB); PG8_STAGE(PG8_SA(1, 0), cA + kstep, voffA); PG8_STAGE(PG8_SB(1, 1), cB + hstep + kstep, voffB);
+        PG8_STAGE(PG8_SB(1, 0), cB + kstepB, voffB); PG8_STAGE(PG8_SA(1, 0), cA + kstepA, voffA); PG8_STAGE(PG8_SB(1, 1), cB + hstepB + kstepB, voffB);
         PG8_WAIT_V(6); PG8_BAR;
     }
     for (;;) {
         const bool has_next = S.next(ui + 1, nxt);
-        const char* nA = has_next ? (const char*)g.A + (size_t)nxt.pm * tstep : cA; const char* nB = has_next ? (const char*)g.Bt + (size_t)nxt.pn * tstep : cB;
+        const char* nA = has_next ? (const char*)g.A + (size_t)nxt.pm * tstepA : cA; const char* nB = has_next ? (const char*)g.Bt + (size_t)nxt.pn * tstepB : cB;
         for (int t = 0; t < nt; t += 2) {
             const bool last = (t == nt - 2);
-            const char* a1 = cA + (size_t)(t + 1) * kstep;
-            const char* a2 = last ? nA : cA + (size_t)(t + 2) * kstep; const char* b2 = last ? nB : cB + (size_t)(t + 2) * kstep;
-            const char* a3 = a2 + kstep; const char* b3 = b2 + kstep;
+            const char* a1 = cA + (size_t)(t + 1) * kstepA;
+            const char* a2 = last ? nA : cA + (size_t)(t + 2) * kstepA; const char* b2 = last ? nB : cB + (size_t)(t + 2) * kstepB;
+            const char* a3 = a2 + kstepA; const char* b3 = b2 + kstepB;
             if (last && has_next) S.a_ready(nxt);
             if constexpr (Epi::MID) { if (t == Epi::MID_T0 || t == Epi::MID_T1) E.mid(acc, cur, t, wr, wc, fr, fq); }
             if constexpr (SP2) {
-            PG8_LDB(B0, 0, 0); PG8_LDB(B1, 0, 1); PG8_SCHED; PG8_LDA(At, 0, 0); PG8_STAGE(PG8_SA(1, 1), a1 + hstep, voffA);
+            PG8_LDB(B0, 0, 0); PG8_LDB(B1, 0, 1); PG8_SCHED; PG8_LDA(At, 0, 0); PG8_STAGE(PG8_SA(1, 1), a1 + hstepA, voffA);
             PG8_WAIT_V(8); PG8_WAIT_L(0); PG8_BAR; PG8_MMA(0, 0, At, B0); PG8_MMA(0, 1, At, B1); PG8_BAR; PG8_SCHED;
-            PG8_LDA(At, 0, 1); PG8_STAGE(PG8_SB(0, 0), b2, voffB); PG8_STAGE(PG8_SB(0, 1), b2 + hstep, voffB); PG8_STAGE(PG8_SA(0, 0), a2, voffA);
+            PG8_LDA(At, 0, 1); PG8_STAGE(PG8_SB(0, 0), b2, voffB); PG8_STAGE(PG8_SB(0, 1), b2 + hstepB, voffB); PG8_STAGE(PG8_SA(0, 0), a2, voffA);
             PG8_WAIT_V(8); PG8_WAIT_L(0); PG8_BAR; PG8_MMA(1, 0, At, B0); PG8_MMA(1, 1, At, B1); PG8_BAR; PG8_SCHED;
-            PG8_LDB(B0, 1, 0); PG8_LDB(B1, 1, 1); PG8_SCHED; PG8_LDA(At, 1, 0); PG8_STAGE(PG8_SA(0, 1), a2 + hstep, voffA);
+            PG8_LDB(B0, 1, 0); PG8_LDB(B1, 1, 1); PG8_SCHED; PG8_LDA(At, 1, 0); PG8_STAGE(PG8_SA(0, 1), a2 + hstepA, voffA);
             PG8_WAIT_V(8); PG8_WAIT_L(0); PG8_BAR; PG8_MMA(0, 0, At, B0); PG8_MMA(0, 1, At, B1); PG8_BAR; PG8_SCHED;
-            PG8_LDA(At, 1, 1); PG8_STAGE(PG8_SB(1, 0), b3, voffB); PG8_STAGE(PG8_SB(1, 1), b3 + hstep, voffB); PG8_STAGE(PG8_SA(1, 0), a3, voffA);
+            PG8_LDA(At, 1, 1); PG8_STAGE(PG8_SB(1, 0), b3, voffB); PG8_STAGE(PG8_SB(1, 1), b3 + hstepB, voffB); PG8_STAGE(PG8_SA(1, 0), a3, voffA);
             PG8_WAIT_V(8); PG8_WAIT_L(0); PG8_BAR; PG8_MMA(1, 0, At, B0); PG8_MMA(1, 1, At, B1); PG8_BAR; PG8_SCHED;
             } else {
-            PG8_LDB(B0, 0, 0); PG8_SCHED; PG8_LDA(At, 0, 0); PG8_STAGE(PG8_SA(1, 1), a1 + hstep, voffA);
+            PG8_LDB(B0, 0, 0); PG8_SCHED; PG8_LDA(At, 0, 0); PG8_STAGE(PG8_SA(1, 1), a1 + hstepA, voffA);
             PG8_WAIT_L(8); PG8_BAR; PG8_WAIT_L(0); PG8_MMA(0, 0, At, B0); PG8_BAR; PG8_SCHED;
             PG8_LDB(B1, 0, 1); PG8_STAGE(PG8_SB(0, 0), b2, voffB);
             PG8_BAR; PG8_WAIT_L(0); PG8_MMA(0, 1, At, B1); PG8_BAR;
             PG8_LDA(At, 0, 1); PG8_STAGE(PG8_SA(0, 0), a2, voffA);
             PG8_BAR; PG8_WAIT_L(0); PG8_MMA(1, 0, At, B0); PG8_BAR; PG8_SCHED;
-            PG8_STAGE(PG8_SB(0, 1), b2 + hstep, voffB);
+            PG8_STAGE(PG8_SB(0, 1), b2 + hstepB, voffB);
             PG8_WAIT_V(6); PG8_BAR; PG8_MMA(1, 1, At, B1); PG8_BAR;
-            PG8_LDB(B0, 1, 0); PG8_SCHED; PG8_LDA(At, 1, 0); PG8_STAGE(PG8_SA(0, 1), a2 + hstep, voffA);
+            PG8_LDB(B0, 1, 0); PG8_SCHED; PG8_LDA(At, 1, 0); PG8_STAGE(PG8_SA(0, 1), a2 + hstepA, voffA);
             PG8_WAIT_L(8); PG8_BAR; PG8_WAIT_L(0); PG8_MMA(0, 0, At, B0); PG8_BAR; PG8_SCHED;
             PG8_LDB(B1, 1, 1); PG8_STAGE(PG8_SB(1, 0), b3, voffB);
             PG8_BAR; PG8_WAIT_L(0); PG8_MMA(0, 1, At, B1); PG8_BAR;
             PG8_LDA(At, 1, 1); PG8_STAGE(PG8_SA(1, 0), a3, voffA);
             PG8_BAR; PG8_WAIT_L(0); PG8_MMA(1, 0, At, B0); PG8_BAR; PG8_SCHED;
-            PG8_STAGE(PG8_SB(1, 1), b3 + hstep, voffB);
+            PG8_STAGE(PG8_SB(1, 1), b3 + hstepB, voffB);
             PG8_WAIT_V(6); PG8_BAR; PG8_MMA(1, 1, At, B1); PG8_BAR;
             }
         }
@@ -276,7 +289,7 @@
     const u64 v = rsq[row];
     return rsqrtf((float)v * (1.0f / (SSQ_SCALE * (float)D)) + EPS);
 }
-__device__ __forceinline__ float sigmoidf_(float x) { return 1.0f / (1.0f + __expf(-x)); }
+__device__ __forceinline__ float sigmoidf_(float x) { return __builtin_amdgcn_rcpf(1.0f + __expf(-x)); }
 
 struct EpiUp {
     static constexpr bool PERM = true, MID = false; static constexpr int MID_T0 = -1, MID_T1 = -1;
@@ -297,6 +310,18 @@
                 u32x4 w; w.x = pg8::cvt_pk_bf16(o[0], o[1]); w.y = pg8::cvt_pk_bf16(o[2], o[3]); w.z = pg8::cvt_pk_bf16(o[4], o[5]); w.w = pg8::cvt_pk_bf16(o[6], o[7]);
                 *(u32x4*)(act + (size_t)row * FF + col0) = w;
             }
+    }
+};
+struct EpiNull {
+    static constexpr bool PERM = true, MID = false; static constexpr int MID_T0 = -1, MID_T1 = -1;
+    __device__ __forceinline__ void mid(f32x4 (&)[2][2][4][2], const pg8::Unit&, int, int, int, int, int) const {}
+    __device__ __forceinline__ void operator()(const f32x4 (&acc)[2][2][4][2], const pg8::Unit&, int, int, int, int) const {
+#pragma unroll
+        for (int ai = 0; ai < 2; ++ai)
+#pragma unroll
+            for (int bj = 0; bj < 2; ++bj)
+#pragma unroll
+                for (int m = 0; m < 4; ++m) asm volatile("" :: "v"(acc[ai][bj][m][0]), "v"(acc[ai][bj][m][1]));
     }
 };
 template <int HALFSC> struct EpiRes {
@@ -307,15 +332,19 @@
         const float sc = HALFSC ? 0.5f : 1.0f;
         const int row0 = u.pm * 256 + wr * 64 + fr, col0 = u.pn * 256 + wc * 32 + 8 * fq;
 #pragma unroll
-        for (int ai = 0; ai < 2; ++ai)
+        for (int ai = 0; ai < 2; ++ai) {
+            f32x4 xa[4][2][2];
+#pragma unroll
+            for (int m = 0; m < 4; ++m)
+#pragma unroll
+                for (int bj = 0; bj < 2; ++bj) { const float* p = x + (size_t)(row0 + ai * 128 + m * 16) * D + col0 + bj * 128; xa[m][bj][0] = *(const f32x4*)p; xa[m][bj][1] = *(const f32x4*)(p + 4); }
 #pragma unroll
             for (int m = 0; m < 4; ++m) {
                 const int row = row0 + ai * 128 + m * 16; float ssq = 0.f;
 #pragma unroll
                 for (int bj = 0; bj < 2; ++bj) {
                     float* p = x + (size_t)row * D + col0 + bj * 128;
-                    f32x4 a = *(const f32x4*)p, b = *(const f32x4*)(p + 4);
-                    a = a + acc[ai][bj][m][0] * sc; b = b + acc[ai][bj][m][1] * sc;
+                    const f32x4 a = xa[m][bj][0] + acc[ai][bj][m][0] * sc, b = xa[m][bj][1] + acc[ai][bj][m][1] * sc;
                     *(f32x4*)p = a; *(f32x4*)(p + 4) = b;
                     ssq += (a[0] * a[0] + a[1] * a[1]) + (a[2] * a[2] + a[3] * a[3]) + (b[0] * b[0] + b[1] * b[1]) + (b[2] * b[2] + b[3] * b[3]);
                     u32x4 w; w.x = pg8::cvt_pk_bf16(a[0], a[1]); w.y = pg8::cvt_pk_bf16(a[2], a[3]); w.z = pg8::cvt_pk_bf16(b[0], b[1]); w.w = pg8::cvt_pk_bf16(b[2], b[3]);
@@ -324,28 +353,66 @@
                 ssq += __shfl_xor(ssq, 16); ssq += __shfl_xor(ssq, 32);
                 if (fq == 0) __hip_atomic_fetch_add(rsq_next + row, (u64)(ssq * SSQ_SCALE), __ATOMIC_RELAXED, __HIP_MEMORY_SCOPE_AGENT);
             }
+        }
     }
 };
 struct EpiIn {
     static constexpr bool PERM = true, MID = false; static constexpr int MID_T0 = -1, MID_T1 = -1;
-    unsigned char* ws; const u64* rsq;
+    unsigned char* ws; const u64* rsq; const float* qkg; LAS unsigned char* lds;
     __device__ __forceinline__ void mid(f32x4 (&)[2][2][4][2], const pg8::Unit&, int, int, int, int, int) const {}
     __device__ __forceinline__ void operator()(const f32x4 (&acc)[2][2][4][2], const pg8::Unit& u, int wr, int wc, int fr, int fq) const {
-        const int c = u.pn; size_t off; int ldc, lc; bool gate = false;
-        if (c < 6) { off = WS_QA; ldc = 1536; lc = c; } else if (c < 12) { off = WS_KA; ldc = 1536; lc = c - 6; } else if (c < 18) { off = WS_VA; ldc = 1536; lc = c - 12; }
-        else if (c < 22) { off = WS_QB; ldc = 1024; lc = c - 18; } else if (c == 22) { off = WS_KB; ldc = 256; lc = 0; } else if (c == 23) { off = WS_VB; ldc = 256; lc = 0; }
-        else if (c < 28) { off = WS_QC; ldc = 1024; lc = c - 24; } else if (c < 32) { off = WS_KC; ldc = 1024; lc = c - 28; } else if (c < 36) { off = WS_VC; ldc = 1024; lc = c - 32; }
+        const int c = u.pn; size_t off; int ldc, lc, gi = -1; bool gate = false;
+        if (c < 6) { off = WS_QA; ldc = 1536; lc = c; gi = 0; } else if (c < 12) { off = WS_KA; ldc = 1536; lc = c - 6; gi = 1; } else if (c < 18) { off = WS_VA; ldc = 1536; lc = c - 12; }
+        else if (c < 22) { off = WS_QB; ldc = 1024; lc = c - 18; gi = 2; } else if (c == 22) { off = WS_KB; ldc = 256; lc = 0; gi = 3; } else if (c == 23) { off = WS_VB; ldc = 256; lc = 0; }
+        else if (c < 28) { off = WS_QC; ldc = 1024; lc = c - 24; gi = 4; } else if (c < 32) { off = WS_KC; ldc = 1024; lc = c - 28; gi = 5; } else if (c < 36) { off = WS_VC; ldc = 1024; lc = c - 32; }
         else { off = WS_G; ldc = 6144; lc = c - 36; gate = true; }
         bf16* dst = (bf16*)(ws + off);
         const int row0 = u.pm * 256 + wr * 64 + fr, col0 = lc * 256 + wc * 32 + 8 * fq;
+        float rs[2][4];
 #pragma unroll
         for (int ai = 0; ai < 2; ++ai)
 #pragma unroll
+            for (int m = 0; m < 4; ++m) rs[ai][m] = rstd_row(rsq, row0 + ai * 128 + m * 16);
+        if (QKN_IN_EPI && gi >= 0) {
+            LAS float* T = (LAS float*)(lds + RING_BYTES + 512);
+#pragma unroll
+            for (int ai = 0; ai < 2; ++ai)
+#pragma unroll
+                for (int m = 0; m < 4; ++m)
+#pragma unroll
+                    for (int bj = 0; bj < 2; ++bj) {
+                        const f32x4 a = acc[ai][bj][m][0], b = acc[ai][bj][m][1];
+                        float p = ((a[0] * a[0] + a[1] * a[1]) + (a[2] * a[2] + a[3] * a[3])) + ((b[0] * b[0] + b[1] * b[1]) + (b[2] * b[2] + b[3] * b[3]));
+                        p *= rs[ai][m] * rs[ai][m];
+                        p += __shfl_xor(p, 16); p += __shfl_xor(p, 32);
+                        if (fq == 0) T[((ai * 128 + wr * 64 + m * 16 + fr) * 2 + bj) * 4 + wc] = p;
+                    }
+            asm volatile("s_waitcnt lgkmcnt(0)" ::: "memory"); __builtin_amdgcn_s_barrier(); asm volatile("" ::: "memory");
+            const f32x4 g0 = *(const f32x4*)(qkg + gi * 128 + wc * 32 + 8 * fq), g1 = *(const f32x4*)(qkg + gi * 128 + wc * 32 + 8 * fq + 4);
+#pragma unroll
+            for (int ai = 0; ai < 2; ++ai)
+#pragma unroll
+                for (int m = 0; m < 4; ++m) {
+                    const int row = row0 + ai * 128 + m * 16;
+#pragma unroll
+                    for (int bj = 0; bj < 2; ++bj) {
+                        const f32x4 t = *(const LAS f32x4*)(T + ((ai * 128 + wr * 64 + m * 16 + fr) * 2 + bj) * 4);
+                        const float sc = rs[ai][m] * rsqrtf(((t[0] + t[1]) + (t[2] + t[3])) * (1.0f / 128.0f) + EPS);
+                        const f32x4 a = acc[ai][bj][m][0] * sc * g0, b = acc[ai][bj][m][1] * sc * g1;
+                        u32x4 w; w.x = pg8::cvt_pk_bf16(a[0], a[1]); w.y = pg8::cvt_pk_bf16(a[2], a[3]); w.z = pg8::cvt_pk_bf16(b[0], b[1]); w.w = pg8::cvt_pk_bf16(b[2], b[3]);
+                        *(u32x4*)(dst + (size_t)row * ldc + col0 + bj * 128) = w;
+                    }
+                }
+            return;
+        }
+#pragma unroll
+        for (int ai = 0; ai < 2; ++ai)
+#pragma unroll
             for (int m = 0; m < 4; ++m) {
-                const int row = row0 + ai * 128 + m * 16; const float rs = rstd_row(rsq, row);
+                const int row = row0 + ai * 128 + m * 16; const float r_ = rs[ai][m];
 #pragma unroll
                 for (int bj = 0; bj < 2; ++bj) {
-                    f32x4 a = acc[ai][bj][m][0] * rs, b = acc[ai][bj][m][1] * rs;
+                    f32x4 a = acc[ai][bj][m][0] * r_, b = acc[ai][bj][m][1] * r_;
                     if (gate) {
 #pragma unroll
                         for (int j = 0; j < 4; ++j) { a[j] = fmaxf(sigmoidf_(a[j]), 1e-30f); b[j] = fmaxf(sigmoidf_(b[j]), 1e-30f); }
@@ -364,24 +431,26 @@
         int frx = fr, fqx = fq; asm volatile("" : "+v"(frx), "+v"(fqx));
         const int row0 = u.pm * 256 + wr * 64 + frx, col0 = u.pn * 256 + wc * 32 + 8 * fqx;
 #pragma unroll
-        for (int ai = 0; ai < 2; ++ai)
-#pragma unroll
-            for (int m = 0; m < 4; ++m) {
-                const int row = row0 + ai * 128 + m * 16;
+        for (int ai = 0; ai < 2; ++ai) {
+            u32x4 na[4][2], nb[4][2];
+#pragma unroll
+            for (int m = 0; m < 4; ++m)
+#pragma unroll
+                for (int bj = 0; bj < 2; ++bj) { const bf16* p = ga + (size_t)(row0 + ai * 128 + m * 16) * 6144 + col0 + bj * 128; na[m][bj] = *(const u32x4*)p; nb[m][bj] = *(const u32x4*)(p + 2048); }
+#pragma unroll
+            for (int m = 0; m < 4; ++m)
 #pragma unroll
                 for (int bj = 0; bj < 2; ++bj) {
-                    const bf16* p = ga + (size_t)row * 6144 + col0 + bj * 128;
-                    const u32x4 na = *(const u32x4*)p, nb = *(const u32x4*)(p + 2048);
 #pragma unroll
                     for (int j = 0; j < 2; ++j) {
-                        acc[ai][bj][m][0][2 * j]     *= bf_lo(na[j]) / bf_lo(nb[j]);
-                        acc[ai][bj][m][0][2 * j + 1] *= bf_hi(na[j]) / bf_hi(nb[j]);
-                        acc[ai][bj][m][1][2 * j]     *= bf_lo(na[2 + j]) / bf_lo(nb[2 + j]);
-                        acc[ai][bj][m][1][2 * j + 1] *= bf_hi(na[2 + j]) / bf_hi(nb[2 + j]);
+                        acc[ai][bj][m][0][2 * j]     *= bf_lo(na[m][bj][j]) * __builtin_amdgcn_rcpf(bf_lo(nb[m][bj][j]));
+                        acc[ai][bj][m][0][2 * j + 1] *= bf_hi(na[m][bj][j]) * __builtin_amdgcn_rcpf(bf_hi(nb[m][bj][j]));
+                        acc[ai][bj][m][1][2 * j]     *= bf_lo(na[m][bj][2 + j]) * __builtin_amdgcn_rcpf(bf_lo(nb[m][bj][2 + j]));
+                        acc[ai][bj][m][1][2 * j + 1] *= bf_hi(na[m][bj][2 + j]) * __builtin_amdgcn_rcpf(bf_hi(nb[m][bj][2 + j]));
                     }
-                    asm volatile("" : "+v"(acc[ai][bj][m][0]), "+v"(acc[ai][bj][m][1]) :: "memory");
                 }
-            }
+            asm volatile("" : "+v"(acc[ai][0][0][0]), "+v"(acc[ai][1][3][1]) :: "memory");
+        }
     }
     __device__ __forceinline__ void operator()(const f32x4 (&acc)[2][2][4][2], const pg8::Unit& u, int wr, int wc, int fr, int fq) const {
         const int row0 = u.pm * 256 + wr * 64 + fr, col0 = u.pn * 256 + wc * 32 + 8 * fq;
@@ -551,18 +620,26 @@
 struct TokLin { int base, pos0, d, r, lim; __device__ __forceinline__ bool operator()(int s, int& row) const { const int p = pos0 + s; row = base + p * d + r; return p >= 0 && p < lim; } };
 struct TokGrid { int base, rlo, cs; __device__ __forceinline__ bool operator()(int s, int& row) const { row = base + (rlo + (s >> 5)) * 64 + cs + (s & 31); return true; } };
 
-template <int NPASS, bool NORM, class TokF>
-__device__ __forceinline__ void stage_slots(LAS unsigned char* lds, const bf16* P, int ld, int npass, const float* gain, int tid, const TokF tokf) {
+#define WG_SYNC() do { asm volatile("s_waitcnt lgkmcnt(0)" ::: "memory"); __builtin_amdgcn_s_barrier(); asm volatile("" ::: "memory"); } while (0)
+constexpr int AT_GAIN_OFF = AT_BIAS_OFF + 1152 * 4;
+static_assert(AT_GAIN_OFF + 768 * 4 <= LDS_BYTES, "attention LDS map");
+template <int NPASS, class TokF>
+__device__ __forceinline__ unsigned stage_load(const bf16* P, int ld, int npass, int tid, const TokF tokf, u32x4 (&v)[NPASS]) {
+    const int ch = tid & 15, sl = tid >> 4; unsigned okm = 0u;
+#pragma unroll
+    for (int i = 0; i < NPASS; ++i) { v[i] = (u32x4){0u, 0u, 0u, 0u}; if (i < npass) { int row; const bool ok = tokf(sl + 32 * i, row); row = ok ? row : tokf.base; okm |= ok ? (1u << i) : 0u;
+            v[i] = *(const u32x4*)(P + (size_t)row * ld + 8 * ch); } }
+    return okm;
+}
+template <int NPASS, bool NORM>
+__device__ __forceinline__ void stage_store(LAS unsigned char* lds, int npass, const LAS float* gain, int tid, const u32x4 (&v)[NPASS], unsigned okm) {
     const int ch = tid & 15, sl = tid >> 4;
-    u32x4 v[NPASS];
-#pragma unroll
-    for (int i = 0; i < NPASS; ++i) { v[i] = (u32x4){0u, 0u, 0u, 0u}; if (i < npass) { int row; const bool ok = tokf(sl + 32 * i, row); row = ok ? row : tokf.base;
-            const u32x4 t = *(const u32x4*)(P + (size_t)row * ld + 8 * ch); v[i].x = ok ? t.x : 0u; v[i].y = ok ? t.y : 0u; v[i].z = ok ? t.z : 0u; v[i].w = ok ? t.w : 0u; } }
     float gn[8];
-    if (NORM) { const f32x4 a = *(const f32x4*)(gain + 8 * ch), b = *(const f32x4*)(gain + 8 * ch + 4); gn[0] = a[0]; gn[1] = a[1]; gn[2] = a[2]; gn[3] = a[3]; gn[4] = b[0]; gn[5] = b[1]; gn[6] = b[2]; gn[7] = b[3]; }
+    if (NORM) { const f32x4 a = *(const LAS f32x4*)(gain + 8 * ch), b = *(const LAS f32x4*)(gain + 8 * ch + 4); gn[0] = a[0]; gn[1] = a[1]; gn[2] = a[2]; gn[3] = a[3]; gn[4] = b[0]; gn[5] = b[1]; gn[6] = b[2]; gn[7] = b[3]; }
 #pragma unroll
     for (int i = 0; i < NPASS; ++i) if (i < npass) {
-        u32x4 w = v[i];
+        const bool ok = (okm >> i) & 1u;
+        u32x4 w; w.x = ok ? v[i].x : 0u; w.y = ok ? v[i].y : 0u; w.z = ok ? v[i].z : 0u; w.w = ok ? v[i].w : 0u;
         if (NORM) {
             float f[8]; float ss = 0.f;
 #pragma unroll
@@ -575,11 +652,12 @@
         *(LAS u32x4*)(lds + off_b((unsigned)(sl + 32 * i), (unsigned)ch)) = w;
     }
 }
+__device__ __forceinline__ void q_issue(const bf16* qrow, int g4, u32x4 (&raw)[4]) {
+#pragma unroll
+    for (int ks = 0; ks < 4; ++ks) raw[ks] = *(const u32x4*)(qrow + 32 * ks + 8 * g4);
+}
 template <bool NORM>
-__device__ __forceinline__ void load_qfrags(const bf16* qrow, const float* gq, int g4, bf16x8 (&qf)[4]) {
-    u32x4 raw[4];
-#pragma unroll
-    for (int ks = 0; ks < 4; ++ks) raw[ks] = *(const u32x4*)(qrow + 32 * ks + 8 * g4);
+__device__ __forceinline__ void q_finish(u32x4 (&raw)[4], const LAS float* gq, int g4, bf16x8 (&qf)[4]) {
     if (NORM) {
         float ss = 0.f;
 #pragma unroll
@@ -589,7 +667,7 @@
         ss += __shfl_xor(ss, 16); ss += __shfl_xor(ss, 32);
         const float rs = rsqrtf(ss * (1.0f / 128.0f) + EPS);
 #pragma unroll
-        for (int ks = 0; ks < 4; ++ks) { const f32x4 ga = *(const f32x4*)(gq + 32 * ks + 8 * g4), gb = *(const f32x4*)(gq + 32 * ks + 8 * g4 + 4);
+        for (int ks = 0; ks < 4; ++ks) { const f32x4 ga = *(const LAS f32x4*)(gq + 32 * ks + 8 * g4), gb = *(const LAS f32x4*)(gq + 32 * ks + 8 * g4 + 4);
             raw[ks][0] = pg8::cvt_pk_bf16(bf_lo(raw[ks][0]) * rs * ga[0], bf_hi(raw[ks][0]) * rs * ga[1]); raw[ks][1] = pg8::cvt_pk_bf16(bf_lo(raw[ks][1]) * rs * ga[2], bf_hi(raw[ks][1]) * rs * ga[3]);
             raw[ks][2] = pg8::cvt_pk_bf16(bf_lo(raw[ks][2]) * rs * gb[0], bf_hi(raw[ks][2]) * rs * gb[1]); raw[ks][3] = pg8::cvt_pk_bf16(bf_lo(raw[ks][3]) * rs * gb[2], bf_hi(raw[ks][3]) * rs * gb[3]); }
     }
@@ -661,120 +739,169 @@
 constexpr float QK_SCALE = 0.08838834764831845f;
 constexpr int NU_A = 1536, NU_B = 512, NU_C = 1024;
 
-__device__ __forceinline__ void attn_unit_A(unsigned char* ws, const float* relb, const float* qkg, LAS unsigned char* lds, int u, int wave_s) {
-    const int tid = tid_of(wave_s);
-    const int lane = tid & 63, wave = __builtin_amdgcn_readfirstlane(tid >> 6), q = lane & 15, g4 = lane >> 4;
-    const int part = u >= 768, uu = part ? u - 768 : u, head12 = uu >> 6; int rem = uu & 63;
-    const int g = head12 >> 2, hh = head12 & 3, d = (g == 0) ? 1 : (g == 1 ? 4 : 16);
-    int base = 0, L = 8192, nbq = 64 / d;
-    if (part) { const int seq = rem >> 5; rem &= 31; base = 8192 + 4096 * seq; L = 4096; nbq = 32 / d; }
-    const int r = rem / nbq, qb = rem % nbq, Ls = L / d, pos0 = 128 * qb - 64;
-    LAS float* bv = (LAS float*)(lds + AT_BIAS_OFF); LAS unsigned char* tab = lds + AT_TAB_OFF;
-    if (tid < 160) { const int dl = tid - 80; float b = 0.f; if (dl >= -64 && dl <= 64) { const int rel = dl * d, n = rel < 0 ? -rel : rel; b = relb[((int)tab[n] + (rel > 0 ? 16 : 0)) * 20 + head12]; } bv[tid] = b; }
-    const TokLin tokf{base, pos0, d, r, Ls};
-    stage_slots<8, NORM_ON_LOAD != 0>(lds, (const bf16*)(ws + WS_KA) + head12 * 128, 1536, 8, qkg + 128, tid, tokf);
+struct DescA { int head12, g, hh, d, base, Ls, r, qb, pos0; };
+__device__ __forceinline__ DescA decode_A(int u) {
+    DescA D_; const int part = u >= 768, uu = part ? u - 768 : u; D_.head12 = uu >> 6; int rem = uu & 63;
+    D_.g = D_.head12 >> 2; D_.hh = D_.head12 & 3; D_.d = (D_.g == 0) ? 1 : (D_.g == 1 ? 4 : 16);
+    int L = 8192, nbq = 64 / D_.d; D_.base = 0;
+    if (part) { const int seq = rem >> 5; rem &= 31; D_.base = 8192 + 4096 * seq; L = 4096; nbq = 32 / D_.d; }
+    D_.r = rem / nbq; D_.qb = rem % nbq; D_.Ls = L / D_.d; D_.pos0 = 128 * D_.qb - 64; return D_;
+}
+__device__ __forceinline__ void run_A(unsigned char* ws, const float* relb, LAS unsigned char* lds, int u0, int u1, int wave_s) {
+    if (u0 >= u1) return;
+    LAS float* bv = (LAS float*)(lds + AT_BIAS_OFF); LAS unsigned char* tab = lds + AT_TAB_OFF; const LAS float* gains = (const LAS float*)(lds + AT_GAIN_OFF);
+    DescA d = decode_A(u0);
+    u32x4 kreg[8]; unsigned kok;
+    { const int tid = tid_of(wave_s); const TokLin tk{d.base, d.pos0, d.d, d.r, d.Ls}; kok = stage_load<8>((const bf16*)(ws + WS_KA) + d.head12 * 128, 1536, 8, tid, tk, kreg); }
+    for (int u = u0; u < u1; ++u) {
+        const int tid = tid_of(wave_s), lane = tid & 63, wave = __builtin_amdgcn_readfirstlane(tid >> 6), q = lane & 15, g4 = lane >> 4;
+        const TokLin tokf{d.base, d.pos0, d.d, d.r, d.Ls};
+        if (tid < 160) { const int dl = tid - 80; float b = 0.f; if (dl >= -64 && dl <= 64) { const int rel = dl * d.d, n = rel < 0 ? -rel : rel; b = relb[((int)tab[n] + (rel > 0 ? 16 : 0)) * 20 + d.head12]; } bv[tid] = b; }
+        stage_store<8, NORM_ON_LOAD != 0>(lds, 8, gains + 128, tid, kreg, kok);
+        const int qrow = d.base + (128 * d.qb + 16 * wave + q) * d.d + d.r;
+        u32x4 qraw[4]; q_issue((const bf16*)(ws + WS_QA) + (size_t)qrow * 1536 + d.head12 * 128, g4, qraw);
+        u32x4 vreg[8]; const unsigned vok = stage_load<8>((const bf16*)(ws + WS_VA) + d.head12 * 128, 1536, 8, tid, tokf, vreg);
+        WG_SYNC();
+        bf16x8 qf[4]; q_finish<NORM_ON_LOAD != 0>(qraw, gains, g4, qf);
+        f32x4 S[9]; st_tiles<9>(lds, 16 * wave, qf, lane, S);
+        const LAS float* bvq = bv + (4 * g4 - q + 16);
+#pragma unroll
+        for (int kk = 0; kk < 9; ++kk)
+#pragma unroll
+            for (int rr = 0; rr < 4; ++rr) {
+                const int delta = 16 * kk + 4 * g4 + rr - q - 64, p = d.pos0 + 16 * (wave + kk) + 4 * g4 + rr;
+                const bool ok = delta >= -64 && delta <= 64 && p >= 0 && p < d.Ls;
+                { const float sb = S[kk][rr] * QK_SCALE + bvq[16 * kk + rr]; S[kk][rr] = ok ? sb : -1e30f; }
+            }
+        bf16x8 P[5]; float inv_l, lse; softmax_pack<9>(S, -1e30f, P, inv_l, lse);
+        WG_SYNC();
+        stage_store<8, false>(lds, 8, nullptr, tid, vreg, vok);
+        DescA dn = d;
+        if (u + 1 < u1) { dn = decode_A(u + 1); const TokLin tkn{dn.base, dn.pos0, dn.d, dn.r, dn.Ls}; kok = stage_load<8>((const bf16*)(ws + WS_KA) + dn.head12 * 128, 1536, 8, tid, tkn, kreg); }
+        WG_SYNC();
+        f32x4 O[8]; pv_tile<9>(lds, 16 * wave, P, lane, O);
+        store_o((bf16*)(ws + WS_OAG) + ((size_t)d.g * M + qrow) * 512 + d.hh * 128, O, inv_l, g4);
+        if (g4 == 0) ((float*)(ws + WS_LSE))[((size_t)d.g * M + qrow) * 4 + d.hh] = lse;
+        WG_SYNC();
+        d = dn;
+    }
+}
+struct DescB { int kvh, base, L, qb, pos0; };
+__device__ __forceinline__ DescB decode_B(int u) {
+    DescB D_; const int part = u >= 256, uu = part ? u - 256 : u; D_.kvh = uu >> 7; const int rem = uu & 127;
+    D_.base = 0; D_.L = 8192; D_.qb = rem;
+    if (part) { const int seq = rem >> 6; D_.qb = rem & 63; D_.base = 8192 + 4096 * seq; D_.L = 4096; }
+    D_.pos0 = 64 * D_.qb - 128; return D_;
+}
+__device__ __forceinline__ void run_B(unsigned char* ws, const float* relb, const float* sinkl, LAS unsigned char* lds, int u0, int u1, int wave_s) {
+    if (u0 >= u1) return;
+    LAS float* bv = (LAS float*)(lds + AT_BIAS_OFF); LAS unsigned char* tab = lds + AT_TAB_OFF; const LAS float* gains = (const LAS float*)(lds + AT_GAIN_OFF);
+    DescB d = decode_B(u0);
+    u32x4 kreg[10]; unsigned kok;
+    { const int tid = tid_of(wave_s); const TokLin tk{d.base, d.pos0, 1, 0, d.L}; kok = stage_load<10>((const bf16*)(ws + WS_KB) + d.kvh * 128, 256, 10, tid, tk, kreg); }
+    for (int u = u0; u < u1; ++u) {
+        const int tid = tid_of(wave_s), lane = tid & 63, wave = __builtin_amdgcn_readfirstlane(tid >> 6), q = lane & 15, g4 = lane >> 4;
+        const int hl = wave & 3, hq = 4 * d.kvh + hl;
+        const TokLin tokf{d.base, d.pos0, 1, 0, d.L};
+        for (int e = tid; e < 1152; e += NWAVES * 64) { const int h = e / 288, dl = e % 288 - 144; float b = 0.f; if (dl >= -128 && dl <= 128) { const int n = dl < 0 ? -dl : dl; b = relb[((int)tab[n] + (dl > 0 ? 16 : 0)) * 20 + 12 + 4 * d.kvh + h]; } bv[e] = b; }
+        stage_store<10, NORM_ON_LOAD != 0>(lds, 10, gains + 3 * 128, tid, kreg, kok);
+        const int tq0 = 2 * (wave >> 2), qrow0 = d.base + 64 * d.qb + 16 * tq0 + q;
+        const bf16* qbase = (const bf16*)(ws + WS_QB) + hq * 128;
+        u32x4 qraw0[4]; q_issue(qbase + (size_t)qrow0 * 1024, g4, qraw0);
+        const float snk = sinkl[hq];
+        u32x4 vreg[10]; const unsigned vok = stage_load<10>((const bf16*)(ws + WS_VB) + d.kvh * 128, 256, 10, tid, tokf, vreg);
+        WG_SYNC();
+        bf16x8 P[2][9]; float inv_l[2];
+#pragma unroll
+        for (int tt = 0; tt < 2; ++tt) {
+            const int tq = tq0 + tt;
+            u32x4 qraw[4];
+            if (tt == 0) {
+#pragma unroll
+                for (int ks = 0; ks < 4; ++ks) qraw[ks] = qraw0[ks];
+            } else q_issue(qbase + (size_t)(qrow0 + 16) * 1024, g4, qraw);
+            bf16x8 qf[4]; q_finish<NORM_ON_LOAD != 0>(qraw, gains + 2 * 128, g4, qf);
+            f32x4 S[17]; st_tiles<17>(lds, 16 * tq, qf, lane, S);
+            const LAS float* bvq = bv + hl * 288 + (4 * g4 - q + 16);
+#pragma unroll
+            for (int kk = 0; kk < 17; ++kk)
+#pragma unroll
+                for (int rr = 0; rr < 4; ++rr) {
+                    const int delta = 16 * kk + 4 * g4 + rr - q - 128, p = d.pos0 + 16 * (tq + kk) + 4 * g4 + rr;
+                    const bool ok = delta >= -128 && delta <= 128 && p >= 0 && p < d.L;
+                    { const float sb = S[kk][rr] * QK_SCALE + bvq[16 * kk + rr]; S[kk][rr] = ok ? sb : -1e30f; }
+                }
+            float lse; softmax_pack<17>(S, snk, P[tt], inv_l[tt], lse);
+        }
+        WG_SYNC();
+        stage_store<10, false>(lds, 10, nullptr, tid, vreg, vok);
+        DescB dn = d;
+        if (u + 1 < u1) { dn = decode_B(u + 1); const TokLin tkn{dn.base, dn.pos0, 1, 0, dn.L}; kok = stage_load<10>((const bf16*)(ws + WS_KB) + dn.kvh * 128, 256, 10, tid, tkn, kreg); }
+        WG_SYNC();
+#pragma unroll
+        for (int tt = 0; tt < 2; ++tt) {
+            const int tq = tq0 + tt, qrow = qrow0 + 16 * tt;
+            f32x4 O[8]; pv_tile<17>(lds, 16 * tq, P[tt], lane, O);
+            store_o((bf16*)(ws + WS_O) + (size_t)qrow * KBR + 512 + hq * 128, O, inv_l[tt], g4);
+        }
+        WG_SYNC();
+        d = dn;
+    }
+}
+struct DescC { int h, base, rows, cb, r0, rlo, nrows, cs; };
+__device__ __forceinline__ DescC decode_C(int u) {
+    DescC D_; const int part = u >= 512, uu = part ? u - 512 : u; D_.h = uu >> 6; int rem = uu & 63;
+    D_.base = 0; D_.rows = 128; D_.cb = rem >> 4; int rb = rem & 15;
+    if (part) { const int seq = rem >> 5; rem &= 31; D_.base = 8192 + 4096 * seq; D_.rows = 64; D_.cb = rem >> 3; rb = rem & 7; }
+    D_.r0 = 8 * rb; D_.rlo = clampi(D_.r0 - 4, 0, D_.rows - 8); const int rhi = clampi(D_.r0 + 3, 0, D_.rows - 8) + 7; D_.nrows = rhi - D_.rlo + 1; D_.cs = clampi(16 * D_.cb - 8, 0, 32); return D_;
+}
+__device__ __forceinline__ void run_C(unsigned char* ws, const float* rpbl, LAS unsigned char* lds, int u0, int u1, int wave_s) {
+    if (u0 >= u1) return;
+    LAS float* bv = (LAS float*)(lds + AT_BIAS_OFF); const LAS float* gains = (const LAS float*)(lds + AT_GAIN_OFF);
+    DescC d = decode_C(u0);
+    u32x4 kreg[15]; unsigned kok;
+    { const int tid = tid_of(wave_s); const TokGrid tk{d.base, d.rlo, d.cs}; kok = stage_load<15>((const bf16*)(ws + WS_KC) + d.h * 128, 1024, d.nrows, tid, tk, kreg); }
+    for (int u = u0; u < u1; ++u) {
+        const int tid = tid_of(wave_s), lane = tid & 63, wave = __builtin_amdgcn_readfirstlane(tid >> 6), q = lane & 15, g4 = lane >> 4;
+        const TokGrid tokf{d.base, d.rlo, d.cs};
+        if (tid < 465) bv[tid] = rpbl[d.h * 465 + tid];
+        stage_store<15, NORM_ON_LOAD != 0>(lds, d.nrows, gains + 5 * 128, tid, kreg, kok);
+        const int r = d.r0 + wave, rsw = clampi(r - 4, 0, d.rows - 8), c = 16 * d.cb + q, qs = clampi(c - 8, 0, 48), qrow = d.base + r * 64 + c;
+        u32x4 qraw[4]; q_issue((const bf16*)(ws + WS_QC) + (size_t)qrow * 1024 + d.h * 128, g4, qraw);
+        u32x4 vreg[15]; const unsigned vok = stage_load<15>((const bf16*)(ws + WS_VC) + d.h * 128, 1024, d.nrows, tid, tokf, vreg);
+        WG_SYNC();
+        bf16x8 qf[4]; q_finish<NORM_ON_LOAD != 0>(qraw, gains + 4 * 128, g4, qf);
+        f32x4 S[16]; st_tiles<16>(lds, 32 * (rsw - d.rlo), qf, lane, S);
+#pragma unroll
+        for (int kk = 0; kk < 16; ++kk)
+#pragma unroll
+            for (int rr = 0; rr < 4; ++rr) {
+                const int kc = d.cs + 16 * (kk & 1) + 4 * g4 + rr, dr = rsw + (kk >> 1) - r, dc = kc - c;
+                const bool ok = kc >= qs && kc < qs + 16;
+                { const float sb = S[kk][rr] * QK_SCALE + bv[(dr + 7) * 31 + clampi(dc + 15, 0, 30)]; S[kk][rr] = ok ? sb : -1e30f; }
+            }
+        bf16x8 P[8]; float inv_l, lse; softmax_pack<16>(S, -1e30f, P, inv_l, lse);
+        WG_SYNC();
+        stage_store<15, false>(lds, d.nrows, nullptr, tid, vreg, vok);
+        DescC dn = d;
+        if (u + 1 < u1) { dn = decode_C(u + 1); const TokGrid tkn{dn.base, dn.rlo, dn.cs}; kok = stage_load<15>((const bf16*)(ws + WS_KC) + dn.h * 128, 1024, dn.nrows, tid, tkn, kreg); }
+        WG_SYNC();
+        f32x4 O[8]; pv_tile<16>(lds, 32 * (rsw - d.rlo), P, lane, O);
+        store_o((bf16*)(ws + WS_O) + (size_t)qrow * KBR + 1536 + d.h * 128, O, inv_l, g4);
+        WG_SYNC();
+        d = dn;
+    }
+}
+__device__ __forceinline__ void attn_fast_phase(unsigned char* ws, const float* relb, const float* qk_norm, const float* sink_all, const float* rpb_all, int l, LAS unsigned char* lds, int wave_s) {
+    { const int tid = tid_of(wave_s); LAS unsigned char* tab = lds + AT_TAB_OFF; LAS float* gains = (LAS float*)(lds + AT_GAIN_OFF);
+      for (int n = tid; n <= 1024; n += NWAVES * 64) tab[n] = (unsigned char)t5_bucket_dev(-n);
+      for (int n = tid; n < 768; n += NWAVES * 64) gains[n] = qk_norm[(size_t)l * 768 + n]; }
     __syncthreads();
-    const int qrow = base + (128 * qb + 16 * wave + q) * d + r;
-    bf16x8 qf[4]; load_qfrags<NORM_ON_LOAD != 0>((const bf16*)(ws + WS_QA) + (size_t)qrow * 1536 + head12 * 128, qkg, g4, qf);
-    f32x4 S[9]; st_tiles<9>(lds, 16 * wave, qf, lane, S);
-    const LAS float* bvq = bv + (4 * g4 - q + 16);
-#pragma unroll
-    for (int kk = 0; kk < 9; ++kk)
-#pragma unroll
-        for (int rr = 0; rr < 4; ++rr) {
-            const int delta = 16 * kk + 4 * g4 + rr - q - 64, p = pos0 + 16 * (wave + kk) + 4 * g4 + rr;
-            const bool ok = delta >= -64 && delta <= 64 && p >= 0 && p < Ls;
-            S[kk][rr] = ok ? S[kk][rr] * QK_SCALE + bvq[16 * kk + rr] : -1e30f;
-        }
-    bf16x8 P[5]; float inv_l, lse; softmax_pack<9>(S, -1e30f, P, inv_l, lse);
-    __syncthreads();
-    stage_slots<8, false>(lds, (const bf16*)(ws + WS_VA) + head12 * 128, 1536, 8, nullptr, tid, tokf);
-    __syncthreads();
-    f32x4 O[8]; pv_tile<9>(lds, 16 * wave, P, lane, O);
-    store_o((bf16*)(ws + WS_OAG) + ((size_t)g * M + qrow) * 512 + hh * 128, O, inv_l, g4);
-    if (g4 == 0) ((float*)(ws + WS_LSE))[((size_t)g * M + qrow) * 4 + hh] = lse;
-    __syncthreads();
-}
-__device__ __forceinline__ void attn_unit_B(unsigned char* ws, const float* relb, const float* qkg, const float* sinkl, LAS unsigned char* lds, int u, int wave_s) {
-    const int tid = tid_of(wave_s);
-    const int lane = tid & 63, wave = __builtin_amdgcn_readfirstlane(tid >> 6), q = lane & 15, g4 = lane >> 4;
-    const int part = u >= 256, uu = part ? u - 256 : u, kvh = uu >> 7; const int rem = uu & 127;
-    int base = 0, L = 8192, qb = rem;
-    if (part) { const int seq = rem >> 6; qb = rem & 63; base = 8192 + 4096 * seq; L = 4096; }
-    const int pos0 = 64 * qb - 128, hl = wave & 3, hq = 4 * kvh + hl;
-    LAS float* bv = (LAS float*)(lds + AT_BIAS_OFF); LAS unsigned char* tab = lds + AT_TAB_OFF;
-    for (int e = tid; e < 1152; e += NWAVES * 64) { const int h = e / 288, dl = e % 288 - 144; float b = 0.f; if (dl >= -128 && dl <= 128) { const int n = dl < 0 ? -dl : dl; b = relb[((int)tab[n] + (dl > 0 ? 16 : 0)) * 20 + 12 + 4 * kvh + h]; } bv[e] = b; }
-    const TokLin tokf{base, pos0, 1, 0, L};
-    stage_slots<10, NORM_ON_LOAD != 0>(lds, (const bf16*)(ws + WS_KB) + kvh * 128, 256, 10, qkg + 3 * 128, tid, tokf);
-    __syncthreads();
-    bf16x8 P[2][9]; float inv_l[2]; const float snk = sinkl[hq];
-#pragma unroll
-    for (int tt = 0; tt < 2; ++tt) {
-        const int tq = 2 * (wave >> 2) + tt, qrow = base + 64 * qb + 16 * tq + q;
-        bf16x8 qf[4]; load_qfrags<NORM_ON_LOAD != 0>((const bf16*)(ws + WS_QB) + (size_t)qrow * 1024 + hq * 128, qkg + 2 * 128, g4, qf);
-        f32x4 S[17]; st_tiles<17>(lds, 16 * tq, qf, lane, S);
-        const LAS float* bvq = bv + hl * 288 + (4 * g4 - q + 16);
-#pragma unroll
-        for (int kk = 0; kk < 17; ++kk)
-#pragma unroll
-            for (int rr = 0; rr < 4; ++rr) {
-                const int delta = 16 * kk + 4 * g4 + rr - q - 128, p = pos0 + 16 * (tq + kk) + 4 * g4 + rr;
-                const bool ok = delta >= -128 && delta <= 128 && p >= 0 && p < L;
-                S[kk][rr] = ok ? S[kk][rr] * QK_SCALE + bvq[16 * kk + rr] : -1e30f;
-            }
-        float lse; softmax_pack<17>(S, snk, P[tt], inv_l[tt], lse);
-    }
-    __syncthreads();
-    stage_slots<10, false>(lds, (const bf16*)(ws + WS_VB) + kvh * 128, 256, 10, nullptr, tid, tokf);
-    __syncthreads();
-#pragma unroll
-    for (int tt = 0; tt < 2; ++tt) {
-        const int tq = 2 * (wave >> 2) + tt, qrow = base + 64 * qb + 16 * tq + q;
-        f32x4 O[8]; pv_tile<17>(lds, 16 * tq, P[tt], lane, O);
-        store_o((bf16*)(ws + WS_O) + (size_t)qrow * KBR + 512 + hq * 128, O, inv_l[tt], g4);
-    }
-    __syncthreads();
-}
-__device__ __forceinline__ void attn_unit_C(unsigned char* ws, const float* qkg, const float* rpbl, LAS unsigned char* lds, int u, int wave_s) {
-    const int tid = tid_of(wave_s);
-    const int lane = tid & 63, wave = __builtin_amdgcn_readfirstlane(tid >> 6), q = lane & 15, g4 = lane >> 4;
-    const int part = u >= 512, uu = part ? u - 512 : u, h = uu >> 6; int rem = uu & 63;
-    int base = 0, rows = 128, cb = rem >> 4, rb = rem & 15;
-    if (part) { const int seq = rem >> 5; rem &= 31; base = 8192 + 4096 * seq; rows = 64; cb = rem >> 3; rb = rem & 7; }
-    const int r0 = 8 * rb, rlo = clampi(r0 - 4, 0, rows - 8), rhi = clampi(r0 + 3, 0, rows - 8) + 7, nrows = rhi - rlo + 1, cs = clampi(16 * cb - 8, 0, 32);
-    LAS float* bv = (LAS float*)(lds + AT_BIAS_OFF);
-    if (tid < 465) bv[tid] = rpbl[h * 465 + tid];
-    const TokGrid tokf{base, rlo, cs};
-    stage_slots<15, NORM_ON_LOAD != 0>(lds, (const bf16*)(ws + WS_KC) + h * 128, 1024, nrows, qkg + 5 * 128, tid, tokf);
-    __syncthreads();
-    const int r = r0 + wave, rsw = clampi(r - 4, 0, rows - 8), c = 16 * cb + q, qs = clampi(c - 8, 0, 48), qrow = base + r * 64 + c;
-    bf16x8 qf[4]; load_qfrags<NORM_ON_LOAD != 0>((const bf16*)(ws + WS_QC) + (size_t)qrow * 1024 + h * 128, qkg + 4 * 128, g4, qf);
-    f32x4 S[16]; st_tiles<16>(lds, 32 * (rsw - rlo), qf, lane, S);
-#pragma unroll
-    for (int kk = 0; kk < 16; ++kk)
-#pragma unroll
-        for (int rr = 0; rr < 4; ++rr) {
-            const int kc = cs + 16 * (kk & 1) + 4 * g4 + rr, dr = rsw + (kk >> 1) - r, dc = kc - c;
-            const bool ok = kc >= qs && kc < qs + 16;
-            S[kk][rr] = ok ? S[kk][rr] * QK_SCALE + bv[(dr + 7) * 31 + clampi(dc + 15, 0, 30)] : -1e30f;
-        }
-    bf16x8 P[8]; float inv_l, lse; softmax_pack<16>(S, -1e30f, P, inv_l, lse);
-    __syncthreads();
-    stage_slots<15, false>(lds, (const bf16*)(ws + WS_VC) + h * 128, 1024, nrows, nullptr, tid, tokf);
-    __syncthreads();
-    f32x4 O[8]; pv_tile<16>(lds, 32 * (rsw - rlo), P, lane, O);
-    store_o((bf16*)(ws + WS_O) + (size_t)qrow * KBR + 1536 + h * 128, O, inv_l, g4);
-    __syncthreads();
-}
-__device__ __forceinline__ void attn_fast_phase(unsigned char* ws, const float* relb, const float* qk_norm, const float* sink_all, const float* rpb_all, int l, LAS unsigned char* lds, int wave_s) {
-    LAS unsigned char* tab = lds + AT_TAB_OFF;
-    for (int n = tid_of(wave_s); n <= 1024; n += NWAVES * 64) tab[n] = (unsigned char)t5_bucket_dev(-n);
-    __syncthreads();
-    const float* qkg = qk_norm + (size_t)l * 6 * 128; const float* sinkl = sink_all + l * 8; const float* rpbl = rpb_all + (size_t)l * 8 * 465;
+    const float* sinkl = sink_all + l * 8; const float* rpbl = rpb_all + (size_t)l * 8 * 465;
     const int G = gridDim.x, vcu = vcu_of();
-    if (FAST_MASK & 1) { const int per = (NU_A + G - 1) / G; for (int u = vcu * per; u < (vcu + 1) * per && u < NU_A; ++u) attn_unit_A(ws, relb, qkg, lds, u, wave_s); }
-    if (FAST_MASK & 2) { const int per = (NU_B + G - 1) / G; for (int u = vcu * per; u < (vcu + 1) * per && u < NU_B; ++u) attn_unit_B(ws, relb, qkg, sinkl, lds, u, wave_s); }
-    if (FAST_MASK & 4) { const int per = (NU_C + G - 1) / G; for (int u = vcu * per; u < (vcu + 1) * per && u < NU_C; ++u) attn_unit_C(ws, qkg, rpbl, lds, u, wave_s); }
+    if (FAST_MASK & 1) { const int per = (NU_A + G - 1) / G, u0 = vcu * per, u1 = (u0 + per < NU_A) ? u0 + per : NU_A; run_A(ws, relb, lds, u0, u1, wave_s); }
+    if (FAST_MASK & 2) { const int per = (NU_B + G - 1) / G, u0 = vcu * per, u1 = (u0 + per < NU_B) ? u0 + per : NU_B; run_B(ws, relb, sinkl, lds, u0, u1, wave_s); }
+    if (FAST_MASK & 4) { const int per = (NU_C + G - 1) / G, u0 = vcu * per, u1 = (u0 + per < NU_C) ? u0 + per : NU_C; run_C(ws, rpbl, lds, u0, u1, wave_s); }
 }
 
 constexpr int NP = 10;
@@ -793,69 +920,93 @@
     if (ONE_LAUNCH) (void)xcd_barrier_post((unsigned*)(kargs()->ws + WS_CTL) + CW_BAR, (volatile LAS unsigned*)(lds + MISC_OFF) + 8, OTID());
     const int lo = args.ph_lo, hi = args.ph_hi;
 #define IN(k) (lo <= (k) && (k) < hi)
-#define SEAM(k) do { if (ONE_LAUNCH && IN(k) && IN((k) + 1)) { XcdBarrier b_; b_.bar = (unsigned*)(kargs()->ws + WS_CTL) + CW_BAR; b_.x = xb_xcc_id(); b_.st = (volatile LAS unsigned*)(lds + MISC_OFF) + 8; xcd_barrier(b_, OTID()); } } while (0)
+#define SEAM(k) do { if (ONE_LAUNCH && IN(k) && IN((k) + 1)) { XcdBarrier b_; b_.bar = (unsigned*)(kargs()->ws + WS_CTL) + CW_BAR; b_.x = xb_xcc_id(); b_.st = (volatile LAS unsigned*)(lds + MISC_OFF) + 8; xcd_barrier(b_, OTID()); if ((PROBE_DUP >> 7) & 1) xcd_barrier(b_, OTID()); } } while (0)
 #define TIDS() const int tid = OTID(), lane = tid & 63, wave = __builtin_amdgcn_readfirstlane(tid >> 6); const int gw = vcu_of() * NWAVES + wave, NGW = (int)gridDim.x * NWAVES; (void)lane; (void)gw; (void)NGW
 
+    for (int rep = 0; rep <= (PROBE_DUP & 1); ++rep)
     if (IN(0)) { KArgs ka = kargs(); TIDS(); prologue(ka, lds, gw, NGW, wave, lane); __syncthreads(); }
     SEAM(0);
     for (int l = 0; l < DEPTH; ++l) {
         const int g0 = 1 + l * NP;
+        for (int rep = 0; rep <= ((PROBE_DUP >> 1) & 1); ++rep)
         if (IN(g0 + PH_UP1)) {
             KArgs ka = kargs(); unsigned char* ws = ka->ws; unsigned char* wl = ws + WS_W + (size_t)l * W_LAYER;
             pg8::Gemm g{(const bf16*)(ws + WS_XB), (const bf16*)(wl + W_1A), M, 2 * FF, D}; pg8::StaticOrder S; S.init(M, 2 * FF, (int)gridDim.x, (int)blockIdx.x);
             EpiUp E{(bf16*)(ws + WS_ACT), (const u64*)(ws + WS_RSQ) + (size_t)(3 * l + 0) * M};
-            pg8::gemm_phase<EpiUp, pg8::StaticOrder, true, true>(lds, g, S, E, OTID());
+            if ((PROBE_DUP >> 8) & 1) { S.r1 = 5; pg8::gemm_phase<EpiUp, pg8::StaticOrder, GEMM_ALIGN, GEMM_SP2>(lds, g, S, E, OTID());
+                { XcdBarrier b_; b_.bar = (unsigned*)(kargs()->ws + WS_CTL) + CW_BAR; b_.x = xb_xcc_id(); b_.st = (volatile LAS unsigned*)(lds + MISC_OFF) + 8; xcd_barrier(b_, OTID()); } S.r0 = 5; S.r1 = 1 << 30; }
+            pg8::gemm_phase<EpiUp, pg8::StaticOrder, GEMM_ALIGN, GEMM_SP2>(lds, g, S, E, OTID());
+        }
+        if ((PROBE_DUP >> 6) & 1) if (IN(g0 + PH_UP1)) {
+            KArgs ka = kargs(); unsigned char* ws = ka->ws; unsigned char* wl = ws + WS_W + (size_t)l * W_LAYER;
+            pg8::Gemm g{(const bf16*)(ws + WS_XB), (const bf16*)(wl + W_1A), M, 2 * FF, D}; pg8::StaticOrder S; S.init(M, 2 * FF, (int)gridDim.x, (int)blockIdx.x);
+            EpiNull E{};
+            pg8::gemm_phase<EpiNull, pg8::StaticOrder, GEMM_ALIGN, GEMM_SP2>(lds, g, S, E, OTID());
         }
         SEAM(g0 + PH_UP1);
         if (IN(g0 + PH_DN1)) {
             KArgs ka = kargs(); unsigned char* ws = ka->ws; unsigned char* wl = ws + WS_W + (size_t)l * W_LAYER;
             pg8::Gemm g{(const bf16*)(ws + WS_ACT), (const bf16*)(wl + W_1B), M, D, FF}; pg8::StaticOrder S; S.init(M, D, (int)gridDim.x, (int)blockIdx.x);
             EpiRes<1> E{ka->out, (bf16*)(ws + WS_XB), (u64*)(ws + WS_RSQ) + (size_t)(3 * l + 1) * M};
-            pg8::gemm_phase<EpiRes<1>, pg8::StaticOrder, true, true>(lds, g, S, E, OTID());
+            pg8::gemm_phase<EpiRes<1>, pg8::StaticOrder, GEMM_ALIGN, GEMM_SP2>(lds, g, S, E, OTID());
+        }
+        if ((PROBE_DUP >> 9) & 1) if (IN(g0 + PH_DN1)) {
+            KArgs ka = kargs(); unsigned char* ws = ka->ws; unsigned char* wl = ws + WS_W + (size_t)l * W_LAYER;
+            pg8::Gemm g{(const bf16*)(ws + WS_ACT), (const bf16*)(wl + W_1B), M, D, FF}; pg8::StaticOrder S; S.init(M, D, (int)gridDim.x, (int)blockIdx.x);
+            if ((PROBE_DUP >> 10) & 1) { g.ablk = true; g.bblk = true; }
+            EpiNull E{};
+            pg8::gemm_phase<EpiNull, pg8::StaticOrder, GEMM_ALIGN, GEMM_SP2>(lds, g, S, E, OTID());
         }
         SEAM(g0 + PH_DN1);
+        for (int rep = 0; rep <= ((PROBE_DUP >> 2) & 1); ++rep)
         if (IN(g0 + PH_IN)) {
             KArgs ka = kargs(); unsigned char* ws = ka->ws; unsigned char* wl = ws + WS_W + (size_t)l * W_LAYER;
             pg8::Gemm g{(const bf16*)(ws + WS_XB), (const bf16*)(wl + W_IN), M, NIN, D}; pg8::StaticOrder S; S.init(M, NIN, (int)gridDim.x, (int)blockIdx.x);
-            EpiIn E{ws, (const u64*)(ws + WS_RSQ) + (size_t)(3 * l + 1) * M};
-            pg8::gemm_phase<EpiIn, pg8::StaticOrder, true, true>(lds, g, S, E, OTID());
+            EpiIn E{ws, (const u64*)(ws + WS_RSQ) + (size_t)(3 * l + 1) * M, ka->in[8] + (size_t)l * 768, lds};
+            pg8::gemm_phase<EpiIn, pg8::StaticOrder, GEMM_ALIGN, GEMM_SP2>(lds, g, S, E, OTID());
         }
         SEAM(g0 + PH_IN);
-        if (!NORM_ON_LOAD && IN(g0 + PH_QKN)) { KArgs ka = kargs(); TIDS(); qknorm_phase(ka->ws, ka->in[8], l, gw, NGW, lane); }
+        if (!NORM_ON_LOAD && !QKN_IN_EPI && IN(g0 + PH_QKN)) { KArgs ka = kargs(); TIDS(); qknorm_phase(ka->ws, ka->in[8], l, gw, NGW, lane); }
         SEAM(g0 + PH_QKN);
+        for (int rep = 0; rep <= ((PROBE_DUP >> 3) & 1); ++rep)
         if (IN(g0 + PH_ATT)) {
             if (FAST_MASK != 0) { KArgs ka = kargs(); attn_fast_phase(ka->ws, ka->in[2], ka->in[8], ka->in[9], ka->in[10], l, lds, wave_s); __syncthreads(); }
             if (FAST_MASK != 7) { KArgs ka = kargs(); TIDS(); attn_naive_phase(ka->ws, ka->in[2], ka->in[9], ka->in[10], l, lds, gw, NGW, wave, lane); __syncthreads(); }
         }
         SEAM(g0 + PH_ATT);
+        for (int rep = 0; rep <= ((PROBE_DUP >> 4) & 1); ++rep)
         if (IN(g0 + PH_CMB)) { KArgs ka = kargs(); TIDS(); combine_phase(ka->ws, gw, NGW, lane); }
         SEAM(g0 + PH_CMB);
+        for (int rep = 0; rep <= ((PROBE_DUP >> 5) & 1); ++rep)
         if (IN(g0 + PH_BR)) {
             KArgs ka = kargs(); unsigned char* ws = ka->ws; unsigned char* wl = ws + WS_W + (size_t)l * W_LAYER;
             pg8::Gemm g{(const bf16*)(ws + WS_O), (const bf16*)(wl + W_BR), M, D, KBR}; pg8::StaticOrder S; S.init(M, D, (int)gridDim.x, (int)blockIdx.x);
             EpiBr E{(const bf16*)(ws + WS_G), (bf16*)(ws + WS_Z)};
-            pg8::gemm_phase<EpiBr, pg8::StaticOrder, true, true>(lds, g, S, E, OTID());
+            pg8::gemm_phase<EpiBr, pg8::StaticOrder, GEMM_ALIGN, GEMM_SP2>(lds, g, S, E, OTID());
         }
         SEAM(g0 + PH_BR);
         if (IN(g0 + PH_OUT)) {
             KArgs ka = kargs(); unsigned char* ws = ka->ws; unsigned char* wl = ws + WS_W + (size_t)l * W_LAYER;
             pg8::Gemm g{(const bf16*)(ws + WS_Z), (const bf16*)(wl + W_O), M, D, D}; pg8::StaticOrder S; S.init(M, D, (int)gridDim.x, (int)blockIdx.x);
             EpiRes<0> E{ka->out, (bf16*)(ws + WS_XB), (u64*)(ws + WS_RSQ) + (size_t)(3 * l + 2) * M};
-            pg8::gemm_phase<EpiRes<0>, pg8::StaticOrder, true, true>(lds, g, S, E, OTID());
+            pg8::gemm_phase<EpiRes<0>, pg8::StaticOrder, GEMM_ALIGN, GEMM_SP2>(lds, g, S, E, OTID());
         }
         SEAM(g0 + PH_OUT);
+        for (int rep = 0; rep <= ((PROBE_DUP >> 1) & 1); ++rep)
         if (IN(g0 + PH_UP2)) {
             KArgs ka = kargs(); unsigned char* ws = ka->ws; unsigned char* wl = ws + WS_W + (size_t)l * W_LAYER;
             pg8::Gemm g{(const bf16*)(ws + WS_XB), (const bf16*)(wl + W_2A), M, 2 * FF, D}; pg8::StaticOrder S; S.init(M, 2 * FF, (int)gridDim.x, (int)blockIdx.x);
             EpiUp E{(bf16*)(ws + WS_ACT), (const u64*)(ws + WS_RSQ) + (size_t)(3 * l + 2) * M};
-            pg8::gemm_phase<EpiUp, pg8::StaticOrder, true, true>(lds, g, S, E, OTID());
+            if ((PROBE_DUP >> 8) & 1) { S.r1 = 5; pg8::gemm_phase<EpiUp, pg8::StaticOrder, GEMM_ALIGN, GEMM_SP2>(lds, g, S, E, OTID());
+                { XcdBarrier b_; b_.bar = (unsigned*)(kargs()->ws + WS_CTL) + CW_BAR; b_.x = xb_xcc_id(); b_.st = (volatile LAS unsigned*)(lds + MISC_OFF) + 8; xcd_barrier(b_, OTID()); } S.r0 = 5; S.r1 = 1 << 30; }
+            pg8::gemm_phase<EpiUp, pg8::StaticOrder, GEMM_ALIGN, GEMM_SP2>(lds, g, S, E, OTID());
         }
         SEAM(g0 + PH_UP2);
         if (IN(g0 + PH_DN2)) {
             KArgs ka = kargs(); unsigned char* ws = ka->ws; unsigned char* wl = ws + WS_W + (size_t)l * W_LAYER;
             pg8::Gemm g{(const bf16*)(ws + WS_ACT), (const bf16*)(wl + W_2B), M, D, FF}; pg8::StaticOrder S; S.init(M, D, (int)gridDim.x, (int)blockIdx.x);
             EpiRes<1> E{ka->out, (bf16*)(ws + WS_XB), (u64*)(ws + WS_RSQ) + (size_t)(3 * l + 3) * M};
-            pg8::gemm_phase<EpiRes<1>, pg8::StaticOrder, true, true>(lds, g, S, E, OTID());
+            pg8::gemm_phase<EpiRes<1>, pg8::StaticOrder, GEMM_ALIGN, GEMM_SP2>(lds, g, S, E, OTID());
         }
         SEAM(g0 + PH_DN2);
     }
```

After: 13.70 ms. 10.5% less time.
